# Performance work log

Hardware: AMD Instinct MI355X
Metric: run time of the kernel (lower is better)

Reference implementation:

```python
"""Hybrid decoder residual block (1 layer), causal.

Sub-layer 1 (token mixing): parallel branches on the same normalised, adaLN-modulated input.
  branch A: multi-scale retention (RetNet), chunkwise-recurrent form.
  branch B: dilated sliding-window softmax attention (LongNet mixture of dilations) with rotary,
            head groups (128,1), (512,4), (2048,16), groups combined by softmax denominators.
  One combined input projection feeds all head groups of both mixers; each branch is projected
  to D_MODEL, merged with per-channel sigmoid gates (one per branch), then one output projection.
Sub-layer 2 (channel mixing): gated MLP with a causal depthwise conv (width 3) before the activation.
Every sub-layer: RMSNorm -> adaLN shift/scale -> sub-layer -> RMSNorm -> adaLN gate -> residual add.

Inputs: x (BATCH, SEQ, D_MODEL) f32, c (BATCH, D_MODEL) f32, positions (BATCH, SEQ) int32,
        learned parameters stacked with a leading DEPTH axis.
Output: (BATCH, SEQ, D_MODEL).
"""
import jax, jax.numpy as jnp
from jax import lax
import numpy as np

D_MODEL = 2048
BATCH = 4
SEQ = 8192
DEPTH = 1

RET_HEADS = 8
RET_QK_DIM = 256
RET_V_DIM = 512
RET_CHUNK = 128
ATT_GROUPS = ((128, 1), (512, 4), (2048, 16))
ATT_HEADS_PER_GROUP = 6
ATT_HEAD_DIM = 128
ATT_BLOCK = 128
ROPE_THETA = 10000.0
D_FF = 5632
CONV_WIDTH = 3
NORM_EPS = 1e-6

N_ATT_GROUPS = len(ATT_GROUPS)
RET_QK_W = RET_HEADS * RET_QK_DIM
RET_V_W = RET_HEADS * RET_V_DIM
ATT_HEADS = N_ATT_GROUPS * ATT_HEADS_PER_GROUP
ATT_W = ATT_HEADS * ATT_HEAD_DIM
IN_PROJ_SIZES = (RET_QK_W, RET_QK_W, RET_V_W, RET_V_W, ATT_W, ATT_W, ATT_W)
IN_PROJ_W = sum(IN_PROJ_SIZES)
N_BRANCHES = 2


def rms_norm(x, gain):
    xf = x.astype(jnp.float32)
    y = xf * lax.rsqrt(jnp.mean(xf * xf, axis=-1, keepdims=True) + NORM_EPS)
    return (y * gain.astype(jnp.float32)).astype(x.dtype)


def modulate(h, shift, scale):
    return h * (1.0 + scale[:, None, :]) + shift[:, None, :]


def rotary(t, positions):
    d = t.shape[-1]
    inv_freq = ROPE_THETA ** (-jnp.arange(0, d, 2, dtype=jnp.float32) / d)
    ang = positions.astype(jnp.float32)[:, :, None] * inv_freq
    cos = jnp.cos(ang)[:, :, None, :]
    sin = jnp.sin(ang)[:, :, None, :]
    tf = t.astype(jnp.float32)
    t1, t2 = tf[..., : d // 2], tf[..., d // 2:]
    out = jnp.concatenate([t1 * cos - t2 * sin, t2 * cos + t1 * sin], axis=-1)
    return out.astype(t.dtype)


def in_projection(h, w_in):
    proj = h @ w_in
    return jnp.split(proj, list(np.cumsum(IN_PROJ_SIZES)[:-1]), axis=-1)


def retention_chunkwise(q, k, v):
    """Multi-scale retention, chunkwise recurrent form.
    q, k: (B, S, H, dk) (already rotated), v: (B, S, H, dv) -> (B, S, H, dv) float32."""
    B, S, H, dk = q.shape
    dv = v.shape[-1]
    C = RET_CHUNK
    N = S // C
    qf = q.astype(jnp.float32)
    kf = k.astype(jnp.float32) * (dk ** -0.5)
    vf = v.astype(jnp.float32)
    log_gamma = jnp.log1p(-jnp.exp2(-5.0 - jnp.arange(H, dtype=jnp.float32)))
    idx = jnp.arange(C, dtype=jnp.float32)
    dist = idx[:, None] - idx[None, :]
    decay_mat = jnp.where(dist[None] >= 0,
                          jnp.exp(jnp.maximum(dist, 0.0)[None] * log_gamma[:, None, None]), 0.0)
    xi = jnp.exp((idx[None, :] + 1.0) * log_gamma[:, None])
    zeta = jnp.exp((C - 1.0 - idx[None, :]) * log_gamma[:, None])
    gamma_c = jnp.exp(C * log_gamma)

    def to_chunks(t):
        return t.reshape(B, N, C, H, t.shape[-1]).transpose(1, 0, 3, 2, 4)

    def step(state, inp):
        qc, kc, vc = inp
        scores = jnp.einsum('bhid,bhjd->bhij', qc, kc) * decay_mat
        inner = jnp.einsum('bhij,bhjv->bhiv', scores, vc)
        cross = jnp.einsum('bhid,bhdv->bhiv', qc, state) * xi[None, :, :, None]
        new_state = state * gamma_c[None, :, None, None] + jnp.einsum(
            'bhjd,bhjv->bhdv', kc, vc * zeta[None, :, :, None])
        return new_state, inner + cross

    state0 = jnp.zeros((B, H, dk, dv), jnp.float32)
    _, out = lax.scan(step, state0, (to_chunks(qf), to_chunks(kf), to_chunks(vf)))
    return out.transpose(1, 0, 3, 2, 4).reshape(B, S, H, dv)


def dilated_window_attention(q, k, v, window, dilation):
    """Causal dilated sliding-window attention for one head group.
    Query t attends to t, t-r, t-2r, ..., t-window (r = dilation). Keys are gathered by stride:
    the sequence is split into r stride classes, in which the pattern is a contiguous causal band
    of span window/r, swept in blocks of ATT_BLOCK queries against the current and previous block.
    q, k, v: (B, S, H, dh). Returns out (B, S, H, dh) and log softmax denominator (B, S, H)."""
    B, S, H, dh = q.shape
    span = window // dilation
    L = ATT_BLOCK
    assert span <= L
    n = S // dilation
    nb = -(-n // L)
    n_pad = nb * L

    def to_classes(t):
        t = t.reshape(B, n, dilation, H, dh).transpose(0, 2, 3, 1, 4)
        t = jnp.pad(t, ((0, 0), (0, 0), (0, 0), (0, n_pad - n), (0, 0)))
        return t.reshape(B, dilation, H, nb, L, dh)

    def with_prev_block(t):
        prev = jnp.pad(t[:, :, :, :-1], ((0, 0), (0, 0), (0, 0), (1, 0), (0, 0), (0, 0)))
        return jnp.concatenate([prev, t], axis=4)

    qb = to_classes(q)
    kw = with_prev_block(to_classes(k))
    vw = with_prev_block(to_classes(v))
    s = jnp.einsum('brhnqd,brhnkd->brhnqk', qb, kw).astype(jnp.float32) * (dh ** -0.5)
    iq = jnp.arange(L)[:, None]
    ik = jnp.arange(2 * L)[None, :]
    blk = jnp.arange(nb)[:, None, None]
    dist = L + iq - ik
    kpos = blk * L - L + ik
    valid = (dist >= 0) & (dist <= span) & (kpos >= 0)
    s = jnp.where(valid, s, -jnp.inf)
    m = jnp.max(s, axis=-1, keepdims=True)
    p = jnp.exp(s - m)
    denom = jnp.sum(p, axis=-1, keepdims=True)
    o = jnp.einsum('brhnqk,brhnkd->brhnqd', p, vw.astype(jnp.float32)) / denom
    lse = (m + jnp.log(denom))[..., 0]
    o = o.reshape(B, dilation, H, n_pad, dh)[:, :, :, :n].transpose(0, 3, 1, 2, 4).reshape(B, S, H, dh)
    lse = lse.reshape(B, dilation, H, n_pad)[..., :n].transpose(0, 3, 1, 2).reshape(B, S, H)
    return o.astype(q.dtype), lse


def hybrid_mixer(h, positions, w_in, ret_norm_gain, w_ret_out, w_att_out,
                 w_branch_gate, b_branch_gate, w_mix_out):
    B, S, _ = h.shape
    rq, rk, rv, rg, aq, ak, av = in_projection(h, w_in)

    rq = rotary(rq.reshape(B, S, RET_HEADS, RET_QK_DIM), positions)
    rk = rotary(rk.reshape(B, S, RET_HEADS, RET_QK_DIM), positions)
    rv = rv.reshape(B, S, RET_HEADS, RET_V_DIM)
    ret = retention_chunkwise(rq, rk, rv)
    ret = ret * lax.rsqrt(jnp.mean(ret * ret, axis=-1, keepdims=True) + NORM_EPS)
    ret = (ret * ret_norm_gain.astype(jnp.float32)).astype(h.dtype).reshape(B, S, RET_V_W)
    y_ret = (jax.nn.silu(rg) * ret) @ w_ret_out

    aq = rotary(aq.reshape(B, S, ATT_HEADS, ATT_HEAD_DIM), positions)
    ak = rotary(ak.reshape(B, S, ATT_HEADS, ATT_HEAD_DIM), positions)
    av = av.reshape(B, S, ATT_HEADS, ATT_HEAD_DIM)
    outs, lses = [], []
    for g, (window, dilation) in enumerate(ATT_GROUPS):
        sl = slice(g * ATT_HEADS_PER_GROUP, (g + 1) * ATT_HEADS_PER_GROUP)
        o, lse = dilated_window_attention(aq[:, :, sl], ak[:, :, sl], av[:, :, sl], window, dilation)
        outs.append(o)
        lses.append(lse)
    alpha = jax.nn.softmax(jnp.stack(lses, axis=0), axis=0)
    att = jnp.concatenate([outs[g] * alpha[g][..., None].astype(h.dtype) for g in range(N_ATT_GROUPS)],
                          axis=2).reshape(B, S, ATT_W)
    y_att = att @ w_att_out

    gates = jax.nn.sigmoid(h @ w_branch_gate + b_branch_gate)
    g_ret, g_att = jnp.split(gates, N_BRANCHES, axis=-1)
    return (g_ret * y_ret + g_att * y_att) @ w_mix_out


def conv_ffn(h, w_ffn_up, conv_w, conv_b, w_ffn_down):
    S = h.shape[1]
    up = h @ w_ffn_up
    a, b = jnp.split(up, 2, axis=-1)
    a_pad = jnp.pad(a, ((0, 0), (CONV_WIDTH - 1, 0), (0, 0)))
    a_conv = conv_b
    for j in range(CONV_WIDTH):
        start = CONV_WIDTH - 1 - j
        a_conv = a_conv + conv_w[j] * a_pad[:, start:start + S]
    return (jax.nn.gelu(a_conv, approximate=True) * b) @ w_ffn_down


def setup_inputs(seed: int = 0) -> dict:
    key = jax.random.key(seed)
    ks = jax.random.split(key, 20)
    f32 = jnp.float32

    def nrm(k, shape, fan_in, mult=1.0):
        return jax.random.normal(k, shape, f32) * (mult * fan_in ** -0.5)

    def gain(k, shape):
        return 1.0 + 0.05 * jax.random.normal(k, shape, f32)

    return {
        "x": jax.random.normal(ks[0], (BATCH, SEQ, D_MODEL), f32),
        "c": jax.random.normal(ks[1], (BATCH, D_MODEL), f32),
        "positions": jnp.broadcast_to(jnp.arange(SEQ, dtype=jnp.int32)[None, :], (BATCH, SEQ)),
        "w_ada": nrm(ks[2], (DEPTH, D_MODEL, 6 * D_MODEL), D_MODEL, 0.5),
        "b_ada": 0.01 * jax.random.normal(ks[3], (DEPTH, 6 * D_MODEL), f32),
        "g_pre_mix": gain(ks[4], (DEPTH, D_MODEL)),
        "w_in": nrm(ks[5], (DEPTH, D_MODEL, IN_PROJ_W), D_MODEL),
        "ret_norm_gain": gain(ks[6], (DEPTH, RET_HEADS, RET_V_DIM)),
        "w_ret_out": nrm(ks[7], (DEPTH, RET_V_W, D_MODEL), RET_V_W),
        "w_att_out": nrm(ks[8], (DEPTH, ATT_W, D_MODEL), ATT_W),
        "w_branch_gate": nrm(ks[9], (DEPTH, D_MODEL, N_BRANCHES * D_MODEL), D_MODEL),
        "b_branch_gate": 0.01 * jax.random.normal(ks[10], (DEPTH, N_BRANCHES * D_MODEL), f32),
        "w_mix_out": nrm(ks[11], (DEPTH, D_MODEL, D_MODEL), D_MODEL),
        "g_post_mix": gain(ks[12], (DEPTH, D_MODEL)),
        "g_pre_ffn": gain(ks[13], (DEPTH, D_MODEL)),
        "w_ffn_up": nrm(ks[14], (DEPTH, D_MODEL, 2 * D_FF), D_MODEL),
        "conv_w": nrm(ks[15], (DEPTH, CONV_WIDTH, D_FF), CONV_WIDTH),
        "conv_b": 0.01 * jax.random.normal(ks[16], (DEPTH, D_FF), f32),
        "w_ffn_down": nrm(ks[17], (DEPTH, D_FF, D_MODEL), D_FF),
        "g_post_ffn": gain(ks[18], (DEPTH, D_MODEL)),
    }


def reference(x, c, positions, w_ada, b_ada, g_pre_mix, w_in, ret_norm_gain, w_ret_out, w_att_out,
              w_branch_gate, b_branch_gate, w_mix_out, g_post_mix, g_pre_ffn, w_ffn_up, conv_w,
              conv_b, w_ffn_down, g_post_ffn):
    cond = jax.nn.silu(c)
    for l in range(DEPTH):
        ada = cond @ w_ada[l] + b_ada[l]
        sh_m, sc_m, gt_m, sh_f, sc_f, gt_f = jnp.split(ada, 6, axis=-1)
        h = modulate(rms_norm(x, g_pre_mix[l]), sh_m, sc_m)
        y = hybrid_mixer(h, positions, w_in[l], ret_norm_gain[l], w_ret_out[l], w_att_out[l],
                         w_branch_gate[l], b_branch_gate[l], w_mix_out[l])
        x = x + gt_m[:, None, :] * rms_norm(y, g_post_mix[l])
        h = modulate(rms_norm(x, g_pre_ffn[l]), sh_f, sc_f)
        y = conv_ffn(h, w_ffn_up[l], conv_w[l], conv_b[l], w_ffn_down[l])
        x = x + gt_f[:, None, :] * rms_norm(y, g_post_ffn[l])
    return x
```

## Files before the change

### kernel.hip

```cpp
#include <hip/hip_runtime.h>
#include <hip/hip_cooperative_groups.h>
#include <cstdio>
#include <cstdint>
namespace cg = cooperative_groups;

#define DI __device__ __forceinline__
#define LAS __attribute__((address_space(3)))
typedef unsigned short bf16_t;
typedef short bf16x8 __attribute__((ext_vector_type(8)));
typedef short s16x4 __attribute__((ext_vector_type(4)));
typedef float f32x4 __attribute__((ext_vector_type(4)));
typedef unsigned u32x4 __attribute__((ext_vector_type(4)));
typedef unsigned u32x2 __attribute__((ext_vector_type(2)));

#ifndef PHMASK
#define PHMASK 0xFFFF
#endif
#ifndef N_LAUNCH_PER_PHASE
#define N_LAUNCH_PER_PHASE 0
#endif

constexpr int T_TOK = 32768, DM = 2048, SEQ = 8192, NB = 4;
constexpr int FF = 5632;
constexpr int LDS_BYTES = 131072;
constexpr size_t MiB = 1u << 20;
constexpr size_t WS_ADA = 0;
constexpr size_t WS_LSE = 1 * MiB;
constexpr size_t WS_RETSS = 4 * MiB;
constexpr size_t WS_WUP = 12 * MiB;
constexpr size_t WS_WDOWN = 56 * MiB;
constexpr size_t WS_WIN = 78 * MiB;
constexpr size_t WS_WGATE = 153 * MiB;
constexpr size_t WS_WRET = 169 * MiB;
constexpr size_t WS_WATT = 185 * MiB;
constexpr size_t WS_WMIX = 194 * MiB;
constexpr size_t WS_H = 206 * MiB;
constexpr size_t WS_RQ = 334 * MiB;
constexpr size_t WS_RK = 462 * MiB;
constexpr size_t WS_AQ = 590 * MiB;
constexpr size_t WS_AK = 734 * MiB;
constexpr size_t WS_AV = 878 * MiB;
constexpr size_t WS_GATES = 334 * MiB;
constexpr size_t WS_U = 734 * MiB;
constexpr size_t WS_U2 = 206 * MiB;
constexpr size_t WS_Y = 334 * MiB;
constexpr size_t WS_H2 = 78 * MiB;
constexpr size_t WS_A = 206 * MiB;
constexpr size_t WS_ACT = 558 * MiB;
constexpr size_t WS_Y2 = 78 * MiB;
constexpr size_t WS_END = 1022 * MiB;

struct Params {
    const float *x, *c; const int* pos;
    const float *w_ada, *b_ada, *g_pre_mix, *w_in, *ret_gain, *w_ret_out, *w_att_out, *w_gate, *b_gate, *w_mix, *g_post_mix, *g_pre_ffn, *w_up, *conv_w, *conv_b, *w_down, *g_post_ffn;
    float* out; unsigned char* ws; int ph_lo, ph_hi;
};

typedef __bf16 bf16x2_t __attribute__((ext_vector_type(2)));
DI unsigned cvt_pk_bf16(float lo, float hi) { bf16x2_t v = {(__bf16)lo, (__bf16)hi}; return __builtin_bit_cast(unsigned, v); }
DI float bflo(unsigned w) { return __uint_as_float(w << 16); }
DI float bfhi(unsigned w) { return __uint_as_float(w & 0xffff0000u); }
DI float wave_sum(float v) {
#pragma unroll
    for (int o = 1; o < 64; o <<= 1) v += __shfl_xor(v, o);
    return v;
}
DI float sigmoidf_(float v) { return __builtin_amdgcn_rcpf(1.0f + __builtin_amdgcn_exp2f(-1.4426950408889634f * v)); }
DI f32x4 mfma16(bf16x8 a, bf16x8 b, f32x4 c) { return __builtin_amdgcn_mfma_f32_16x16x32_bf16(a, b, c, 0, 0, 0); }
DI s16x4 tr_read(LAS unsigned char* p) { return __builtin_amdgcn_ds_read_tr16_b64_v4i16((LAS s16x4*)p); }
DI bf16x8 tr_read2(LAS unsigned char* p0, LAS unsigned char* p1) { s16x4 lo = tr_read(p0), hi = tr_read(p1); return __builtin_shufflevector(lo, hi, 0, 1, 2, 3, 4, 5, 6, 7); }

namespace pg8 {
constexpr int BM = 256, BK = 64, HALF = 128, HTB = HALF * BK * 2, STAGE_BYTES = 8 * HTB, NXCD = 8, WGM = 8;
DI int lds_byte(int r, int c) { const int st = (r >> 4) * 2 + (c >> 5), rr = r & 15, cc = c & 31, ob = rr * 64 + cc * 2; return st * 1024 + (ob ^ (((ob >> 9) & 1) << 5)); }
DI void stage_rc(int b, int& R, int& C) { const int st = b / 1024, sb = b % 1024, swz = sb ^ (((sb >> 9) & 1) << 5); R = (st >> 1) * 16 + swz / 64; C = (st & 1) * 32 + (swz % 64) / 2; }
struct Unit { int pm, pn; };
struct Gemm { const bf16_t* A; const bf16_t* Bt; int M, N, K; const bf16_t* A1; const bf16_t* Bt1; int K1; };
struct StaticOrder {
    int nM, nN, nwg, G, c, skip_lo, skip_n;
    DI void init(int M, int N, int G_, int c_, int slo = 1 << 30, int sn = 0) { nM = M / BM; nN = N / BM; nwg = nM * nN; G = G_; c = c_; skip_lo = slo; skip_n = sn; }
    DI bool next(int i, Unit& u) const {
        const long L = (long)i * G + c; if (L >= nwg) return false;
        int wgid = (int)L; { const int q = nwg / NXCD, r = nwg % NXCD, xcd = wgid % NXCD, off = wgid / NXCD; wgid = (xcd < r ? xcd * (q + 1) : r * (q + 1) + (xcd - r) * q) + off; }
        const int nig = WGM * nN, gid = wgid / nig, fm = gid * WGM, gsz = (nM - fm) < WGM ? (nM - fm) : WGM;
        u.pm = fm + ((wgid % nig) % gsz); u.pn = (wgid % nig) / gsz; if (u.pn >= skip_lo) u.pn += skip_n; return true;
    }
};

template <int NSEG, class Epi>
DI void gemm_phase(LAS unsigned char* lds, const Gemm g, const StaticOrder& S, const Epi& E) {
    const int tid = threadIdx.x, wid = __builtin_amdgcn_readfirstlane(tid >> 6), lane = tid & 63, wr = wid >> 2, wc = wid & 3, fr = lane & 15, fq = lane >> 4;
    int Rr[2], Cc[2];
#pragma unroll
    for (int i = 0; i < 2; ++i) stage_rc(tid * 16 + i * 8192, Rr[i], Cc[i]);
    const size_t kstep = (size_t)(BK * 2);
    const unsigned ldsw = (unsigned)wid * 1024u;
    const int aoff = lds_byte(wr * 64 + fr, fq * 8), boff = lds_byte(wc * 32 + fr, fq * 8);
#define PG8_SA(b, h) (((b) * 2 + (h)) * HTB)
#define PG8_SB(b, h) ((4 + (b) * 2 + (h)) * HTB)
#define PG8_STAGE(bufoff, gbase, VO) do { _Pragma("unroll") for (int _i = 0; _i < 2; ++_i) \
        __builtin_amdgcn_global_load_lds((const unsigned*)((const char*)(gbase) + VO[_i]), (LAS unsigned*)(lds + (bufoff) + ldsw + _i * 8192), 16, 0, 0); } while (0)
#define PG8_LDA(dst, b, h) do { _Pragma("unroll") for (int m = 0; m < 4; ++m) _Pragma("unroll") for (int k = 0; k < 2; ++k) dst[m][k] = *(const LAS bf16x8*)(lds + PG8_SA(b, h) + aoff + m * 2048 + k * 1024); } while (0)
#define PG8_LDB(dst, b, h) do { _Pragma("unroll") for (int n = 0; n < 2; ++n) _Pragma("unroll") for (int k = 0; k < 2; ++k) dst[n][k] = *(const LAS bf16x8*)(lds + PG8_SB(b, h) + boff + n * 2048 + k * 1024); } while (0)
#define PG8_MMA(ai, bj, At, Bt) do { __builtin_amdgcn_s_setprio(1); _Pragma("unroll") for (int m = 0; m < 4; ++m) _Pragma("unroll") for (int n = 0; n < 2; ++n) _Pragma("unroll") for (int k = 0; k < 2; ++k) \
        acc[ai][bj][m][n] = __builtin_amdgcn_mfma_f32_16x16x32_bf16(Bt[n][k], At[m][k], acc[ai][bj][m][n], 0, 0, 0); __builtin_amdgcn_s_setprio(0); } while (0)
#define PG8_WAIT_V(n) asm volatile("s_waitcnt vmcnt(" #n ")" ::: "memory")
#define PG8_WAIT_L(n) asm volatile("s_waitcnt lgkmcnt(" #n ")" ::: "memory")
#define PG8_BAR __builtin_amdgcn_s_barrier()
#define PG8_SCHED __builtin_amdgcn_sched_barrier(0)
    Unit cur, nxt; int ti = 0, seg = 0;
    if (!S.next(0, cur)) return;
    f32x4 acc[2][2][4][2];
#pragma unroll
    for (int a = 0; a < 2; ++a)
#pragma unroll
        for (int b = 0; b < 2; ++b)
#pragma unroll
            for (int m = 0; m < 4; ++m)
#pragma unroll
                for (int n = 0; n < 2; ++n) acc[a][b][m][n] = (f32x4){0.f, 0.f, 0.f, 0.f};
    bf16x8 At[4][2], B0[2][2], B1[2][2];
    int Kc = g.K;
    unsigned voffC[2];
#pragma unroll
    for (int i = 0; i < 2; ++i) voffC[i] = (unsigned)(Rr[i] * Kc + Cc[i]) * 2u;
    size_t hstepC = (size_t)HALF * Kc * 2;
    const char* cA = (const char*)g.A + (size_t)cur.pm * 2 * hstepC; const char* cB = (const char*)g.Bt + (size_t)cur.pn * 2 * hstepC;
    PG8_STAGE(PG8_SB(0, 0), cB, voffC); PG8_STAGE(PG8_SA(0, 0), cA, voffC); PG8_STAGE(PG8_SB(0, 1), cB + hstepC, voffC); PG8_STAGE(PG8_SA(0, 1), cA + hstepC, voffC);
    if (wr == 1) PG8_BAR;
    PG8_WAIT_V(4); PG8_BAR;
    PG8_STAGE(PG8_SB(1, 0), cB + kstep, voffC); PG8_STAGE(PG8_SA(1, 0), cA + kstep, voffC); PG8_STAGE(PG8_SB(1, 1), cB + hstepC + kstep, voffC);
    PG8_WAIT_V(6); PG8_BAR;
    for (;;) {
        bool has_next; int nseg = 0;
        if (NSEG > 1 && seg + 1 < NSEG) { has_next = true; nxt = cur; nseg = seg + 1; }
        else has_next = S.next(ti + 1, nxt);
        int Kn = Kc; const char* nA = cA; const char* nB = cB;
        if (has_next) { Kn = (NSEG > 1 && nseg == 1) ? g.K1 : g.K;
            nA = (const char*)((NSEG > 1 && nseg == 1) ? g.A1 : g.A) + (size_t)nxt.pm * 256 * Kn * 2; nB = (const char*)((NSEG > 1 && nseg == 1) ? g.Bt1 : g.Bt) + (size_t)nxt.pn * 256 * Kn * 2; }
        unsigned voffN[2];
#pragma unroll
        for (int i = 0; i < 2; ++i) voffN[i] = (NSEG > 1) ? (unsigned)(Rr[i] * Kn + Cc[i]) * 2u : voffC[i];
        const size_t hstepN = (NSEG > 1) ? (size_t)HALF * Kn * 2 : hstepC;
        const int nt = Kc / BK;
        for (int t = 0; t < nt; t += 2) {
            const bool last = (t == nt - 2);
            const char* a1 = cA + (size_t)(t + 1) * kstep;
            const char* a2 = last ? nA : cA + (size_t)(t + 2) * kstep; const char* b2 = last ? nB : cB + (size_t)(t + 2) * kstep;
            const char* a3 = a2 + kstep; const char* b3 = b2 + kstep;
            unsigned v2[2]; v2[0] = (NSEG > 1 && last) ? voffN[0] : voffC[0]; v2[1] = (NSEG > 1 && last) ? voffN[1] : voffC[1];
            const size_t h2 = (NSEG > 1 && last) ? hstepN : hstepC;
            PG8_LDB(B0, 0, 0); PG8_SCHED; PG8_LDA(At, 0, 0); PG8_STAGE(PG8_SA(1, 1), a1 + hstepC, voffC);
            PG8_WAIT_L(8); PG8_BAR; PG8_WAIT_L(0); PG8_MMA(0, 0, At, B0); PG8_BAR; PG8_SCHED;
            PG8_LDB(B1, 0, 1); PG8_STAGE(PG8_SB(0, 0), b2, v2);
            PG8_BAR; PG8_WAIT_L(0); PG8_MMA(0, 1, At, B1); PG8_BAR;
            PG8_LDA(At, 0, 1); PG8_STAGE(PG8_SA(0, 0), a2, v2);
            PG8_BAR; PG8_WAIT_L(0); PG8_MMA(1, 0, At, B0); PG8_BAR; PG8_SCHED;
            PG8_STAGE(PG8_SB(0, 1), b2 + h2, v2);
            PG8_WAIT_V(6); PG8_BAR; PG8_MMA(1, 1, At, B1); PG8_BAR;
            PG8_LDB(B0, 1, 0); PG8_SCHED; PG8_LDA(At, 1, 0); PG8_STAGE(PG8_SA(0, 1), a2 + h2, v2);
            PG8_WAIT_L(8); PG8_BAR; PG8_WAIT_L(0); PG8_MMA(0, 0, At, B0); PG8_BAR; PG8_SCHED;
            PG8_LDB(B1, 1, 1); PG8_STAGE(PG8_SB(1, 0), b3, v2);
            PG8_BAR; PG8_WAIT_L(0); PG8_MMA(0, 1, At, B1); PG8_BAR;
            PG8_LDA(At, 1, 1); PG8_STAGE(PG8_SA(1, 0), a3, v2);
            PG8_BAR; PG8_WAIT_L(0); PG8_MMA(1, 0, At, B0); PG8_BAR; PG8_SCHED;
            PG8_STAGE(PG8_SB(1, 1), b3 + h2, v2);
            PG8_WAIT_V(6); PG8_BAR; PG8_MMA(1, 1, At, B1); PG8_BAR;
        }
        if constexpr (NSEG > 1) { if (seg + 1 < NSEG) E.mid(acc, cur, wr, wc, fr, fq); else E(acc, cur, wr, wc, fr, fq); }
        else E(acc, cur, wr, wc, fr, fq);
        if (!has_next) break;
        if (NSEG == 1 || nseg == 0) {
#pragma unroll
            for (int a = 0; a < 2; ++a)
#pragma unroll
                for (int b = 0; b < 2; ++b)
#pragma unroll
                    for (int m = 0; m < 4; ++m)
#pragma unroll
                        for (int n = 0; n < 2; ++n) acc[a][b][m][n] = (f32x4){0.f, 0.f, 0.f, 0.f};
            ++ti;
        }
        cur = nxt; cA = nA; cB = nB; seg = nseg;
        if (NSEG > 1) { Kc = Kn; voffC[0] = voffN[0]; voffC[1] = voffN[1]; hstepC = hstepN; }
    }
    PG8_WAIT_V(0);
    if (wr == 0) PG8_BAR;
    PG8_BAR;
#undef PG8_SA
#undef PG8_SB
#undef PG8_STAGE
#undef PG8_LDA
#undef PG8_LDB
#undef PG8_MMA
#undef PG8_WAIT_V
#undef PG8_WAIT_L
#undef PG8_BAR
#undef PG8_SCHED
}
}
using pg8::Unit;
typedef f32x4 AccT[2][2][4][2];

DI u32x4 pack8(const f32x4& v0, const f32x4& v1) { u32x4 w; w.x = cvt_pk_bf16(v0[0], v0[1]); w.y = cvt_pk_bf16(v0[2], v0[3]); w.z = cvt_pk_bf16(v1[0], v1[1]); w.w = cvt_pk_bf16(v1[2], v1[3]); return w; }

struct EpiStoreBf16 {
    bf16_t* O; int ld;
    DI void operator()(const AccT& acc, const Unit& u, int wr, int wc, int fr, int fq) const {
        const int row0 = u.pm * 256 + wr * 64 + fr, col0 = u.pn * 256 + wc * 32 + 8 * fq;
#pragma unroll
        for (int ai = 0; ai < 2; ++ai)
#pragma unroll
            for (int m = 0; m < 4; ++m) { bf16_t* rowp = O + (size_t)(row0 + ai * 128 + m * 16) * ld + col0;
#pragma unroll
                for (int bj = 0; bj < 2; ++bj) *(u32x4*)(rowp + bj * 128) = pack8(acc[ai][bj][m][0], acc[ai][bj][m][1]); }
    }
};

template <int HD>
DI void rope_store(const AccT& acc, int rowbase, const int* pos, bf16_t* dst, int ld, int c1, int half, int ibase, float scale) {
    float invf[2][4];
#pragma unroll
    for (int n = 0; n < 2; ++n)
#pragma unroll
        for (int j = 0; j < 4; ++j) invf[n][j] = exp2f(-(float)(ibase + 4 * n + j) * (2.0f / HD) * 13.287712379549449f);
#pragma unroll
    for (int ai = 0; ai < 2; ++ai)
#pragma unroll
        for (int m = 0; m < 4; ++m) {
            const int row = rowbase + ai * 128 + m * 16; const float ps = (float)pos[row];
            f32x4 o1[2], o2[2];
#pragma unroll
            for (int n = 0; n < 2; ++n)
#pragma unroll
                for (int j = 0; j < 4; ++j) {
                    const float ang = ps * invf[n][j]; const float rev = __builtin_amdgcn_fractf(ang * 0.15915494309189535f);
                    const float sn = __builtin_amdgcn_sinf(rev), cs = __builtin_amdgcn_cosf(rev);
                    const float t1 = acc[ai][0][m][n][j], t2 = acc[ai][1][m][n][j];
                    o1[n][j] = (t1 * cs - t2 * sn) * scale; o2[n][j] = (t2 * cs + t1 * sn) * scale;
                }
            bf16_t* rowp = dst + (size_t)row * ld + c1;
            *(u32x4*)rowp = pack8(o1[0], o1[1]); *(u32x4*)(rowp + half) = pack8(o2[0], o2[1]);
        }
}

struct EpiInProj {
    bf16_t *rq, *rk, *rv, *aq, *ak, *av; const int* pos;
    DI void operator()(const AccT& acc, const Unit& u, int wr, int wc, int fr, int fq) const {
        const int pn = u.pn, rowbase = u.pm * 256 + wr * 64 + fr;
        if (pn < 16) {
            bf16_t* dst = pn < 8 ? rq : rk; const float scale = pn < 8 ? 1.0f : 0.0625f;
            rope_store<256>(acc, rowbase, pos, dst, 2048, 256 * (pn & 7) + 32 * wc + 8 * fq, 128, 32 * wc + 8 * fq, scale);
        } else if (pn < 32) {
            const int col0 = (pn - 16) * 256 + wc * 32 + 8 * fq;
#pragma unroll
            for (int ai = 0; ai < 2; ++ai)
#pragma unroll
                for (int m = 0; m < 4; ++m) { bf16_t* rowp = rv + (size_t)(rowbase + ai * 128 + m * 16) * 4096 + col0;
#pragma unroll
                    for (int bj = 0; bj < 2; ++bj) *(u32x4*)(rowp + bj * 128) = pack8(acc[ai][bj][m][0], acc[ai][bj][m][1]); }
        } else if (pn < 66) {
            const int q9 = pn - 48; bf16_t* dst = q9 < 9 ? aq : ak; const int t9 = q9 < 9 ? q9 : q9 - 9;
            const int head = 2 * t9 + (wc >> 1), ib = 32 * (wc & 1) + 8 * fq;
            rope_store<128>(acc, rowbase, pos, dst, 2304, head * 128 + ib, 64, ib, 1.0f);
        } else {
            const int col0 = (pn - 66) * 256 + wc * 32 + 8 * fq;
#pragma unroll
            for (int ai = 0; ai < 2; ++ai)
#pragma unroll
                for (int m = 0; m < 4; ++m) { bf16_t* rowp = av + (size_t)(rowbase + ai * 128 + m * 16) * 2304 + col0;
#pragma unroll
                    for (int bj = 0; bj < 2; ++bj) *(u32x4*)(rowp + bj * 128) = pack8(acc[ai][bj][m][0], acc[ai][bj][m][1]); }
        }
    }
};

struct EpiRetGate {
    bf16_t* ret; const float* retss; const float* gain;
    DI void operator()(const AccT& acc, const Unit& u, int wr, int wc, int fr, int fq) const {
        const int rowbase = u.pm * 256 + wr * 64 + fr, head = u.pn >> 1;
#pragma unroll
        for (int ai = 0; ai < 2; ++ai)
#pragma unroll
            for (int m = 0; m < 4; ++m) {
                const int row = rowbase + ai * 128 + m * 16;
                const f32x4 s0 = *(const f32x4*)(retss + ((size_t)row * 8 + head) * 8), s1 = *(const f32x4*)(retss + ((size_t)row * 8 + head) * 8 + 4);
                const float ss = ((s0[0] + s0[1]) + (s0[2] + s0[3])) + ((s1[0] + s1[1]) + (s1[2] + s1[3]));
                const float rs = __builtin_amdgcn_rsqf(ss * (1.0f / 512.0f) + 1e-6f);
#pragma unroll
                for (int bj = 0; bj < 2; ++bj) {
                    const int col = u.pn * 256 + bj * 128 + wc * 32 + 8 * fq;
                    bf16_t* pr = ret + (size_t)row * 4096 + col;
                    const u32x4 rr = *(const u32x4*)pr; const f32x4 g0 = *(const f32x4*)(gain + col), g1 = *(const f32x4*)(gain + col + 4);
                    const float rf[8] = {bflo(rr.x), bfhi(rr.x), bflo(rr.y), bfhi(rr.y), bflo(rr.z), bfhi(rr.z), bflo(rr.w), bfhi(rr.w)};
                    f32x4 o0, o1;
#pragma unroll
                    for (int j = 0; j < 4; ++j) {
                        const float a0 = acc[ai][bj][m][0][j], a1 = acc[ai][bj][m][1][j];
                        o0[j] = a0 * sigmoidf_(a0) * (rf[j] * rs * g0[j]); o1[j] = a1 * sigmoidf_(a1) * (rf[4 + j] * rs * g1[j]);
                    }
                    *(u32x4*)pr = pack8(o0, o1);
                }
            }
    }
};

struct EpiGates {
    bf16_t* O; const float* bias;
    DI void operator()(const AccT& acc, const Unit& u, int wr, int wc, int fr, int fq) const {
        const int rowbase = u.pm * 256 + wr * 64 + fr;
#pragma unroll
        for (int bj = 0; bj < 2; ++bj) {
            const int col = u.pn * 256 + bj * 128 + wc * 32 + 8 * fq;
            const f32x4 b0 = *(const f32x4*)(bias + col), b1 = *(const f32x4*)(bias + col + 4);
#pragma unroll
            for (int ai = 0; ai < 2; ++ai)
#pragma unroll
                for (int m = 0; m < 4; ++m) {
                    f32x4 o0, o1;
#pragma unroll
                    for (int j = 0; j < 4; ++j) { o0[j] = sigmoidf_(acc[ai][bj][m][0][j] + b0[j]); o1[j] = sigmoidf_(acc[ai][bj][m][1][j] + b1[j]); }
                    *(u32x4*)(O + (size_t)(rowbase + ai * 128 + m * 16) * 4096 + col) = pack8(o0, o1);
                }
        }
    }
};

struct EpiYMerge {
    const bf16_t* gates; bf16_t* U2;
    DI void mid(AccT& acc, const Unit& u, int wr, int wc, int fr, int fq) const {
        const int rowbase = u.pm * 256 + wr * 64 + fr;
#pragma unroll
        for (int ai = 0; ai < 2; ++ai)
#pragma unroll
            for (int m = 0; m < 4; ++m) {
                const int row = rowbase + ai * 128 + m * 16;
#pragma unroll
                for (int bj = 0; bj < 2; ++bj) {
                    const int col = u.pn * 256 + bj * 128 + wc * 32 + 8 * fq;
                    const u32x4 gr = *(const u32x4*)(gates + (size_t)row * 4096 + col), ga = *(const u32x4*)(gates + (size_t)row * 4096 + 2048 + col);
                    const float r[8] = {bflo(gr.x), bfhi(gr.x), bflo(gr.y), bfhi(gr.y), bflo(gr.z), bfhi(gr.z), bflo(gr.w), bfhi(gr.w)};
                    const float a[8] = {bflo(ga.x), bfhi(ga.x), bflo(ga.y), bfhi(ga.y), bflo(ga.z), bfhi(ga.z), bflo(ga.w), bfhi(ga.w)};
#pragma unroll
                    for (int j = 0; j < 4; ++j) { acc[ai][bj][m][0][j] *= r[j] * __builtin_amdgcn_rcpf(fmaxf(a[j], 1e-30f)); acc[ai][bj][m][1][j] *= r[4 + j] * __builtin_amdgcn_rcpf(fmaxf(a[4 + j], 1e-30f)); }
                }
            }
    }
    DI void operator()(const AccT& acc, const Unit& u, int wr, int wc, int fr, int fq) const {
        const int rowbase = u.pm * 256 + wr * 64 + fr;
#pragma unroll
        for (int ai = 0; ai < 2; ++ai)
#pragma unroll
            for (int m = 0; m < 4; ++m) {
                const int row = rowbase + ai * 128 + m * 16;
#pragma unroll
                for (int bj = 0; bj < 2; ++bj) {
                    const int col = u.pn * 256 + bj * 128 + wc * 32 + 8 * fq;
                    const u32x4 gg = *(const u32x4*)(gates + (size_t)row * 4096 + 2048 + col);
                    f32x4 o0 = acc[ai][bj][m][0], o1 = acc[ai][bj][m][1];
                    o0[0] *= bflo(gg.x); o0[1] *= bfhi(gg.x); o0[2] *= bflo(gg.y); o0[3] *= bfhi(gg.y);
                    o1[0] *= bflo(gg.z); o1[1] *= bfhi(gg.z); o1[2] *= bflo(gg.w); o1[3] *= bfhi(gg.w);
                    *(u32x4*)(U2 + (size_t)row * 2048 + col) = pack8(o0, o1);
                }
            }
    }
};

DI float gelu_tanh(float v) {
    const float uu = 0.7978845608028654f * (v + 0.044715f * v * v * v);
    const float e = __builtin_amdgcn_exp2f(2.8853900817779268f * uu);
    return v - v * __builtin_amdgcn_rcpf(e + 1.0f);
}
struct EpiConvAct {
    const bf16_t* A; bf16_t* ACT; const float* conv_w; const float* conv_b;
    DI void operator()(const AccT& acc, const Unit& u, int wr, int wc, int fr, int fq) const {
        const int rowbase = u.pm * 256 + wr * 64 + fr;
#pragma unroll
        for (int bj = 0; bj < 2; ++bj) {
            const int col = u.pn * 256 + bj * 128 + wc * 32 + 8 * fq;
            float w0[8], w1[8], w2[8], cb[8];
#pragma unroll
            for (int e = 0; e < 8; ++e) { w0[e] = conv_w[col + e]; w1[e] = conv_w[FF + col + e]; w2[e] = conv_w[2 * FF + col + e]; cb[e] = conv_b[col + e]; }
#pragma unroll
            for (int ai = 0; ai < 2; ++ai)
#pragma unroll
                for (int m = 0; m < 4; ++m) {
                    const int row = rowbase + ai * 128 + m * 16; const int s = row & (SEQ - 1);
                    const bf16_t* pa = A + (size_t)row * FF + col;
                    const u32x4 z = {0u, 0u, 0u, 0u};
                    const u32x4 a0 = *(const u32x4*)pa;
                    const u32x4 a1 = s >= 1 ? *(const u32x4*)(pa - FF) : z;
                    const u32x4 a2 = s >= 2 ? *(const u32x4*)(pa - 2 * FF) : z;
                    const float f0[8] = {bflo(a0.x), bfhi(a0.x), bflo(a0.y), bfhi(a0.y), bflo(a0.z), bfhi(a0.z), bflo(a0.w), bfhi(a0.w)};
                    const float f1[8] = {bflo(a1.x), bfhi(a1.x), bflo(a1.y), bfhi(a1.y), bflo(a1.z), bfhi(a1.z), bflo(a1.w), bfhi(a1.w)};
                    const float f2[8] = {bflo(a2.x), bfhi(a2.x), bflo(a2.y), bfhi(a2.y), bflo(a2.z), bfhi(a2.z), bflo(a2.w), bfhi(a2.w)};
                    f32x4 o0, o1;
#pragma unroll
                    for (int j = 0; j < 4; ++j) {
                        const float c0 = cb[j] + w0[j] * f0[j] + w1[j] * f1[j] + w2[j] * f2[j];
                        const float c1 = cb[4 + j] + w0[4 + j] * f0[4 + j] + w1[4 + j] * f1[4 + j] + w2[4 + j] * f2[4 + j];
                        o0[j] = gelu_tanh(c0) * acc[ai][bj][m][0][j]; o1[j] = gelu_tanh(c1) * acc[ai][bj][m][1][j];
                    }
                    *(u32x4*)(ACT + (size_t)row * FF + col) = pack8(o0, o1);
                }
        }
    }
};

DI int invperm32(int c) { return 16 * ((c >> 2) & 1) + 4 * (c >> 3) + (c & 3); }
DI int slot_std(int c) { return (c & ~31) | invperm32(c & 31); }
DI int slot_win(int c) {
    if (c >= 12288 && c < 16896) { const int tc = c & 255, hh = tc >> 7, bj = (tc >> 6) & 1, i64 = tc & 63, x = 64 * hh + i64; return (c & ~255) + 128 * bj + (x & ~31) + invperm32(x & 31); }
    return slot_std(c);
}
DI void transpose_item(const float* W, int K, int N, bf16_t* WT, int mode, LAS float* scr, int item, int lane) {
    const int nblk = N / 32, kb = item / nblk, nb = item % nblk, k0 = 64 * kb, n0 = 32 * nb;
#pragma unroll 8
    for (int i = 0; i < 32; ++i) { const int kk = 2 * i + (lane >> 5); scr[kk * 33 + (lane & 31)] = W[(size_t)(k0 + kk) * N + n0 + (lane & 31)]; }
    asm volatile("s_waitcnt lgkmcnt(0)" ::: "memory");
    const int c = lane & 7;
#pragma unroll
    for (int j = 0; j < 4; ++j) { const int n = (lane >> 3) + 8 * j; const LAS float* s = scr + (8 * c) * 33 + n;
        u32x4 o; o.x = cvt_pk_bf16(s[0 * 33], s[1 * 33]); o.y = cvt_pk_bf16(s[2 * 33], s[3 * 33]); o.z = cvt_pk_bf16(s[4 * 33], s[5 * 33]); o.w = cvt_pk_bf16(s[6 * 33], s[7 * 33]);
        const int drow = mode ? slot_win(n0 + n) : slot_std(n0 + n);
        *(u32x4*)(WT + (size_t)drow * K + k0 + 8 * c) = o; }
    asm volatile("s_waitcnt lgkmcnt(0)" ::: "memory");
}

DI void phase0(const Params& p, LAS unsigned char* lds) {
    const int tid = threadIdx.x, lane = tid & 63, wave = tid >> 6;
    LAS float* sc = (LAS float*)lds;
    LAS float* red = sc + 8192;
    float* ada = (float*)(p.ws + WS_ADA);
    for (int i = tid; i < 8192; i += 512) { const float v = p.c[i]; sc[i] = v / (1.0f + __expf(-v)); }
    __syncthreads();
    for (int cb = blockIdx.x; cb < 256; cb += gridDim.x) {
        if (lane < 48) {
            float a0 = 0.f, a1 = 0.f, a2 = 0.f, a3 = 0.f;
            const float* wp = p.w_ada + (size_t)(256 * wave) * 12288 + 48 * cb + lane;
#pragma unroll 8
            for (int k = 0; k < 256; ++k) { const float wv = wp[(size_t)k * 12288]; const int kk = 256 * wave + k;
                a0 += sc[kk] * wv; a1 += sc[2048 + kk] * wv; a2 += sc[4096 + kk] * wv; a3 += sc[6144 + kk] * wv; }
            red[(wave * 4 + 0) * 48 + lane] = a0; red[(wave * 4 + 1) * 48 + lane] = a1; red[(wave * 4 + 2) * 48 + lane] = a2; red[(wave * 4 + 3) * 48 + lane] = a3;
        }
        __syncthreads();
        if (tid < 192) { const int b = tid / 48, l = tid % 48; float s = 0.f;
#pragma unroll
            for (int w = 0; w < 8; ++w) s += red[(w * 4 + b) * 48 + l];
            ada[b * 12288 + 48 * cb + l] = s + p.b_ada[48 * cb + l]; }
        __syncthreads();
    }
    LAS float* scr = (LAS float*)(lds + 40960 + wave * 8448);
    const int gw = blockIdx.x * 8 + wave, NGW = gridDim.x * 8;
    constexpr int I_IN = (2048 / 64) * (19200 / 32), I_GATE = (2048 / 64) * (4096 / 32), I_RET = (4096 / 64) * (2048 / 32), I_ATT = (2304 / 64) * (2048 / 32),
                  I_MIX = (2048 / 64) * (2048 / 32), I_UP = (2048 / 64) * (11264 / 32), I_DOWN = (5632 / 64) * (2048 / 32);
    constexpr int NITEMS = I_IN + I_GATE + I_RET + I_ATT + I_MIX + I_UP + I_DOWN;
    for (int it = gw; it < NITEMS; it += NGW) {
        int r = it;
        if (r < I_IN) { transpose_item(p.w_in, 2048, 19200, (bf16_t*)(p.ws + WS_WIN), 1, scr, r, lane); continue; } r -= I_IN;
        if (r < I_GATE) { transpose_item(p.w_gate, 2048, 4096, (bf16_t*)(p.ws + WS_WGATE), 0, scr, r, lane); continue; } r -= I_GATE;
        if (r < I_RET) { transpose_item(p.w_ret_out, 4096, 2048, (bf16_t*)(p.ws + WS_WRET), 0, scr, r, lane); continue; } r -= I_RET;
        if (r < I_ATT) { transpose_item(p.w_att_out, 2304, 2048, (bf16_t*)(p.ws + WS_WATT), 0, scr, r, lane); continue; } r -= I_ATT;
        if (r < I_MIX) { transpose_item(p.w_mix, 2048, 2048, (bf16_t*)(p.ws + WS_WMIX), 0, scr, r, lane); continue; } r -= I_MIX;
        if (r < I_UP) { transpose_item(p.w_up, 2048, 11264, (bf16_t*)(p.ws + WS_WUP), 0, scr, r, lane); continue; } r -= I_UP;
        transpose_item(p.w_down, 5632, 2048, (bf16_t*)(p.ws + WS_WDOWN), 0, scr, r, lane);
    }
}

DI void phase_h(const Params& p) {
    const int lane = threadIdx.x & 63, wave = threadIdx.x >> 6;
    const float* ada = (const float*)(p.ws + WS_ADA); bf16_t* H = (bf16_t*)(p.ws + WS_H);
    for (int row = blockIdx.x * 8 + wave; row < T_TOK; row += gridDim.x * 8) {
        const float* xr = p.x + (size_t)row * DM; const int b = row / SEQ;
        f32x4 v[4][2]; float ss = 0.f;
#pragma unroll
        for (int it = 0; it < 4; ++it) { const int col = (it * 64 + lane) * 8; v[it][0] = *(const f32x4*)(xr + col); v[it][1] = *(const f32x4*)(xr + col + 4);
#pragma unroll
            for (int j = 0; j < 4; ++j) ss += v[it][0][j] * v[it][0][j] + v[it][1][j] * v[it][1][j]; }
        const float r = 1.0f / sqrtf(wave_sum(ss) * (1.0f / DM) + 1e-6f);
#pragma unroll
        for (int it = 0; it < 4; ++it) { const int col = (it * 64 + lane) * 8;
            f32x4 o[2];
#pragma unroll
            for (int hh = 0; hh < 2; ++hh) { const f32x4 g = *(const f32x4*)(p.g_pre_mix + col + 4 * hh), sh = *(const f32x4*)(ada + b * 12288 + col + 4 * hh), scl = *(const f32x4*)(ada + b * 12288 + 2048 + col + 4 * hh);
#pragma unroll
                for (int j = 0; j < 4; ++j) o[hh][j] = v[it][hh][j] * r * g[j] * (1.0f + scl[j]) + sh[j]; }
            *(u32x4*)(H + (size_t)row * DM + col) = pack8(o[0], o[1]); }
    }
}

DI void phase_postmix(const Params& p) {
    const int lane = threadIdx.x & 63, wave = threadIdx.x >> 6;
    const float* ada = (const float*)(p.ws + WS_ADA); const bf16_t* Y = (const bf16_t*)(p.ws + WS_Y); bf16_t* H2 = (bf16_t*)(p.ws + WS_H2);
    for (int row = blockIdx.x * 8 + wave; row < T_TOK; row += gridDim.x * 8) {
        const int b = row / SEQ; const float* ab = ada + b * 12288;
        f32x4 y[4][2]; float ss = 0.f;
#pragma unroll
        for (int it = 0; it < 4; ++it) { const int col = (it * 64 + lane) * 8; const u32x4 w = *(const u32x4*)(Y + (size_t)row * DM + col);
            y[it][0] = (f32x4){bflo(w.x), bfhi(w.x), bflo(w.y), bfhi(w.y)}; y[it][1] = (f32x4){bflo(w.z), bfhi(w.z), bflo(w.w), bfhi(w.w)};
#pragma unroll
            for (int j = 0; j < 4; ++j) ss += y[it][0][j] * y[it][0][j] + y[it][1][j] * y[it][1][j]; }
        const float ry = 1.0f / sqrtf(wave_sum(ss) * (1.0f / DM) + 1e-6f);
        float s1 = 0.f;
#pragma unroll
        for (int it = 0; it < 4; ++it) { const int col = (it * 64 + lane) * 8;
#pragma unroll
            for (int hh = 0; hh < 2; ++hh) { const f32x4 xv = *(const f32x4*)(p.x + (size_t)row * DM + col + 4 * hh), g = *(const f32x4*)(p.g_post_mix + col + 4 * hh), gt = *(const f32x4*)(ab + 4096 + col + 4 * hh);
                f32x4 o;
#pragma unroll
                for (int j = 0; j < 4; ++j) { o[j] = xv[j] + gt[j] * (y[it][hh][j] * ry * g[j]); s1 += o[j] * o[j]; }
                y[it][hh] = o; *(f32x4*)(p.out + (size_t)row * DM + col + 4 * hh) = o; } }
        const float r1 = 1.0f / sqrtf(wave_sum(s1) * (1.0f / DM) + 1e-6f);
#pragma unroll
        for (int it = 0; it < 4; ++it) { const int col = (it * 64 + lane) * 8; f32x4 o[2];
#pragma unroll
            for (int hh = 0; hh < 2; ++hh) { const f32x4 g = *(const f32x4*)(p.g_pre_ffn + col + 4 * hh), sh = *(const f32x4*)(ab + 6144 + col + 4 * hh), scl = *(const f32x4*)(ab + 8192 + col + 4 * hh);
#pragma unroll
                for (int j = 0; j < 4; ++j) o[hh][j] = y[it][hh][j] * r1 * g[j] * (1.0f + scl[j]) + sh[j]; }
            *(u32x4*)(H2 + (size_t)row * DM + col) = pack8(o[0], o[1]); }
    }
}

DI void phase_final(const Params& p) {
    const int lane = threadIdx.x & 63, wave = threadIdx.x >> 6;
    const float* ada = (const float*)(p.ws + WS_ADA); const bf16_t* Y = (const bf16_t*)(p.ws + WS_Y2);
    for (int row = blockIdx.x * 8 + wave; row < T_TOK; row += gridDim.x * 8) {
        const int b = row / SEQ; const float* ab = ada + b * 12288;
        f32x4 y[4][2]; float ss = 0.f;
#pragma unroll
        for (int it = 0; it < 4; ++it) { const int col = (it * 64 + lane) * 8; const u32x4 w = *(const u32x4*)(Y + (size_t)row * DM + col);
            y[it][0] = (f32x4){bflo(w.x), bfhi(w.x), bflo(w.y), bfhi(w.y)}; y[it][1] = (f32x4){bflo(w.z), bfhi(w.z), bflo(w.w), bfhi(w.w)};
#pragma unroll
            for (int j = 0; j < 4; ++j) ss += y[it][0][j] * y[it][0][j] + y[it][1][j] * y[it][1][j]; }
        const float ry = 1.0f / sqrtf(wave_sum(ss) * (1.0f / DM) + 1e-6f);
#pragma unroll
        for (int it = 0; it < 4; ++it) { const int col = (it * 64 + lane) * 8;
#pragma unroll
            for (int hh = 0; hh < 2; ++hh) { float* po = p.out + (size_t)row * DM + col + 4 * hh; const f32x4 xv = *(const f32x4*)po, g = *(const f32x4*)(p.g_post_ffn + col + 4 * hh), gt = *(const f32x4*)(ab + 10240 + col + 4 * hh);
                f32x4 o;
#pragma unroll
                for (int j = 0; j < 4; ++j) o[j] = xv[j] + gt[j] * (y[it][hh][j] * ry * g[j]);
                *(f32x4*)po = o; } }
    }
}

DI void phase_alpha(const Params& p) {
    bf16_t* att = (bf16_t*)(p.ws + WS_AQ); const float* lse = (const float*)(p.ws + WS_LSE);
    const int lane = threadIdx.x & 63, wave = threadIdx.x >> 6;
    for (int t = blockIdx.x * 8 + wave; t < T_TOK; t += gridDim.x * 8) {
        const float l = lse[(size_t)t * 18 + (lane < 18 ? lane : 0)];
        const int j = lane % 6;
        const float l0 = __shfl(l, j), l1 = __shfl(l, 6 + j), l2 = __shfl(l, 12 + j);
        const float mm = fmaxf(l0, fmaxf(l1, l2)); const float e0 = __expf(l0 - mm), e1 = __expf(l1 - mm), e2 = __expf(l2 - mm);
        const float al_lane = __expf(l - mm) / (e0 + e1 + e2);
        u32x4* row = (u32x4*)(att + (size_t)t * 2304);
        u32x4 w[5];
#pragma unroll
        for (int k = 0; k < 5; ++k) { const int ch = lane + 64 * k; if (ch < 288) w[k] = row[ch]; }
#pragma unroll
        for (int k = 0; k < 5; ++k) { const int ch = lane + 64 * k; const float al = __shfl(al_lane, (ch < 288 ? ch : 0) >> 4);
            if (ch < 288) { u32x4 o;
                o.x = cvt_pk_bf16(bflo(w[k].x) * al, bfhi(w[k].x) * al); o.y = cvt_pk_bf16(bflo(w[k].y) * al, bfhi(w[k].y) * al);
                o.z = cvt_pk_bf16(bflo(w[k].z) * al, bfhi(w[k].z) * al); o.w = cvt_pk_bf16(bflo(w[k].w) * al, bfhi(w[k].w) * al);
                row[ch] = o; } }
    }
}

DI void phase_retention(const Params& p, LAS unsigned char* lds) {
    const int tid = threadIdx.x, lane = tid & 63, w = tid >> 6, fr = lane & 15, fq = lane >> 4;
    LAS unsigned char* Qs = lds; LAS unsigned char* Ks = lds + 33792; LAS unsigned char* Vs = lds + 67584; LAS unsigned char* St = lds + 76800; LAS unsigned char* Ps = lds + 110592;
    LAS float* red = (LAS float*)(lds + 119808);
    const bf16_t* rq = (const bf16_t*)(p.ws + WS_RQ); const bf16_t* rk = (const bf16_t*)(p.ws + WS_RK); bf16_t* rv = (bf16_t*)p.out; float* retss = (float*)(p.ws + WS_RETSS);
    for (int item = blockIdx.x; item < 256; item += gridDim.x) {
        const int q5 = item >> 3, bh = (item & 7) * 4 + (q5 & 3), slice = q5 >> 2, b = bh >> 3, h = bh & 7;
        const float lg = log1pf(-exp2f(-5.0f - (float)h));
        const float gamma_c = expf(64.0f * lg);
        const float xv = expf(-lg * (float)((tid >> 3) + 1));
        const float xo0 = expf(lg * (float)(32 * (w & 1) + fr + 1)), xo1 = expf(lg * (float)(32 * (w & 1) + 16 + fr + 1));
        const size_t tok0 = (size_t)b * SEQ;
        const bf16_t* qbase = rq + tok0 * 2048 + h * 256 + (tid & 31) * 8; const bf16_t* kbase = rk + tok0 * 2048 + h * 256 + (tid & 31) * 8;
        bf16_t* vbase = rv + tok0 * 4096 + h * 512 + slice * 64;
        u32x4 pq[4], pk[4], pv;
        f32x4 Sreg[2][4];
#pragma unroll
        for (int a = 0; a < 2; ++a)
#pragma unroll
            for (int bb = 0; bb < 4; ++bb) Sreg[a][bb] = (f32x4){0.f, 0.f, 0.f, 0.f};
        for (int i = tid; i < 33792 / 16; i += 512) ((LAS u32x4*)St)[i] = (u32x4){0u, 0u, 0u, 0u};
#define RET_LOAD(c) do { _Pragma("unroll") for (int i = 0; i < 4; ++i) { const int row = (tid + 512 * i) >> 5; \
            pq[i] = *(const u32x4*)(qbase + (size_t)(64 * (c) + row) * 2048); pk[i] = *(const u32x4*)(kbase + (size_t)(64 * (c) + row) * 2048); } \
            pv = *(const u32x4*)(vbase + (size_t)(64 * (c) + (tid >> 3)) * 4096 + (tid & 7) * 8); } while (0)
#define RET_STORE() do { _Pragma("unroll") for (int i = 0; i < 4; ++i) { const int e = tid + 512 * i, row = e >> 5, pc = e & 31; \
            *(LAS u32x4*)(Qs + row * 528 + pc * 16) = pq[i]; *(LAS u32x4*)(Ks + row * 528 + pc * 16) = pk[i]; } \
            { u32x4 o; o.x = cvt_pk_bf16(bflo(pv.x) * xv, bfhi(pv.x) * xv); o.y = cvt_pk_bf16(bflo(pv.y) * xv, bfhi(pv.y) * xv); \
              o.z = cvt_pk_bf16(bflo(pv.z) * xv, bfhi(pv.z) * xv); o.w = cvt_pk_bf16(bflo(pv.w) * xv, bfhi(pv.w) * xv); \
              *(LAS u32x4*)(Vs + (tid >> 3) * 144 + (tid & 7) * 16) = o; } } while (0)
        RET_LOAD(0); RET_STORE();
        __syncthreads();
        for (int c = 0; c < 128; ++c) {
            if (c + 1 < 128) RET_LOAD(c + 1);
            {
                const int jt = w >> 1, it0 = (w & 1) * 2;
                f32x4 sa[2] = {(f32x4){0.f, 0.f, 0.f, 0.f}, (f32x4){0.f, 0.f, 0.f, 0.f}};
#pragma unroll
                for (int ks = 0; ks < 8; ++ks) {
                    const bf16x8 kf = *(const LAS bf16x8*)(Ks + (16 * jt + fr) * 528 + (32 * ks + 8 * fq) * 2);
#pragma unroll
                    for (int t = 0; t < 2; ++t) { const bf16x8 qf = *(const LAS bf16x8*)(Qs + (16 * (it0 + t) + fr) * 528 + (32 * ks + 8 * fq) * 2); sa[t] = mfma16(kf, qf, sa[t]); }
                }
#pragma unroll
                for (int t = 0; t < 2; ++t) { const int iq = 16 * (it0 + t) + fr, jk0 = 16 * jt + 4 * fq;
                    u32x2 o; o.x = cvt_pk_bf16(jk0 + 0 <= iq ? sa[t][0] : 0.f, jk0 + 1 <= iq ? sa[t][1] : 0.f); o.y = cvt_pk_bf16(jk0 + 2 <= iq ? sa[t][2] : 0.f, jk0 + 3 <= iq ? sa[t][3] : 0.f);
                    *(LAS u32x2*)(Ps + iq * 144 + jk0 * 2) = o; }
            }
            {
#pragma unroll
                for (int ks = 0; ks < 2; ++ks) {
                    const int j0 = 32 * ks + 8 * fq + (fr >> 2);
                    bf16x8 kt[2], vf[4];
#pragma unroll
                    for (int dd = 0; dd < 2; ++dd) { LAS unsigned char* a0 = Ks + j0 * 528 + (16 * (2 * w + dd) + 4 * (fr & 3)) * 2; kt[dd] = tr_read2(a0, a0 + 4 * 528); }
#pragma unroll
                    for (int vt = 0; vt < 4; ++vt) { LAS unsigned char* a0 = Vs + j0 * 144 + (16 * vt + 4 * (fr & 3)) * 2; vf[vt] = tr_read2(a0, a0 + 4 * 144); }
#pragma unroll
                    for (int dd = 0; dd < 2; ++dd)
#pragma unroll
                        for (int vt = 0; vt < 4; ++vt) Sreg[dd][vt] = mfma16(kt[dd], vf[vt], Sreg[dd][vt]);
                }
#pragma unroll
                for (int dd = 0; dd < 2; ++dd)
#pragma unroll
                    for (int vt = 0; vt < 4; ++vt) Sreg[dd][vt] *= gamma_c;
            }
            __syncthreads();
            {
                const int vt = w >> 1, it0 = (w & 1) * 2;
                f32x4 oa[2] = {(f32x4){0.f, 0.f, 0.f, 0.f}, (f32x4){0.f, 0.f, 0.f, 0.f}};
#pragma unroll
                for (int ks = 0; ks < 8; ++ks) {
                    const bf16x8 sf = *(const LAS bf16x8*)(St + (16 * vt + fr) * 528 + (32 * ks + 8 * fq) * 2);
#pragma unroll
                    for (int t = 0; t < 2; ++t) { const bf16x8 qf = *(const LAS bf16x8*)(Qs + (16 * (it0 + t) + fr) * 528 + (32 * ks + 8 * fq) * 2); oa[t] = mfma16(sf, qf, oa[t]); }
                }
#pragma unroll
                for (int ks = 0; ks < 2; ++ks) {
                    const int j0 = 32 * ks + 8 * fq + (fr >> 2);
                    LAS unsigned char* a0 = Vs + j0 * 144 + (16 * vt + 4 * (fr & 3)) * 2; const bf16x8 vf = tr_read2(a0, a0 + 4 * 144);
#pragma unroll
                    for (int t = 0; t < 2; ++t) { const bf16x8 pf = *(const LAS bf16x8*)(Ps + (16 * (it0 + t) + fr) * 144 + (32 * ks + 8 * fq) * 2); oa[t] = mfma16(vf, pf, oa[t]); }
                }
#pragma unroll
                for (int t = 0; t < 2; ++t) { const int iq = 16 * (it0 + t) + fr; oa[t] *= (t == 0 ? xo0 : xo1);
                    u32x2 o; o.x = cvt_pk_bf16(oa[t][0], oa[t][1]); o.y = cvt_pk_bf16(oa[t][2], oa[t][3]);
                    *(u32x2*)(vbase + (size_t)(64 * c + iq) * 4096 + 16 * vt + 4 * fq) = o;
                    float ss = (oa[t][0] * oa[t][0] + oa[t][1] * oa[t][1]) + (oa[t][2] * oa[t][2] + oa[t][3] * oa[t][3]);
                    ss += __shfl_xor(ss, 16); ss += __shfl_xor(ss, 32);
                    if (fq == 0) red[iq * 4 + vt] = ss; }
            }
            __syncthreads();
#pragma unroll
            for (int dd = 0; dd < 2; ++dd)
#pragma unroll
                for (int vt = 0; vt < 4; ++vt) { u32x2 o; o.x = cvt_pk_bf16(Sreg[dd][vt][0], Sreg[dd][vt][1]); o.y = cvt_pk_bf16(Sreg[dd][vt][2], Sreg[dd][vt][3]);
                    *(LAS u32x2*)(St + (16 * vt + fr) * 528 + (16 * (2 * w + dd) + 4 * fq) * 2) = o; }
            if (c + 1 < 128) RET_STORE();
            if (tid < 64) retss[((tok0 + 64 * c + tid) * 8 + h) * 8 + slice] = (red[tid * 4 + 0] + red[tid * 4 + 1]) + (red[tid * 4 + 2] + red[tid * 4 + 3]);
            __syncthreads();
        }
#undef RET_LOAD
#undef RET_STORE
    }
}

DI void phase_attention(const Params& p, LAS unsigned char* lds) {
    const int tid = threadIdx.x, lane = tid & 63, w = tid >> 6, fr = lane & 15, fq = lane >> 4;
    LAS unsigned char* Ks = lds; LAS unsigned char* Vs = lds + 52224; LAS unsigned char* Ps = lds + 104448;
    LAS float* mx = (LAS float*)(lds + 130048); LAS float* sm = mx + 128;
    bf16_t* aq = (bf16_t*)(p.ws + WS_AQ); const bf16_t* ak = (const bf16_t*)(p.ws + WS_AK); const bf16_t* av = (const bf16_t*)(p.ws + WS_AV); float* lse = (float*)(p.ws + WS_LSE);
    for (int item = blockIdx.x; item < 9216; item += gridDim.x) {
        const int hf = item & 1; int rest = item >> 1; const int cbk = rest & 63; rest >>= 6; const int head = rest % 18, b = rest / 18;
        const int g = head / 6, rsh = 2 * g, r = 1 << rsh, cls = cbk & (r - 1), nb = cbk >> rsh;
        const int pq0 = nb * 128 + 64 * hf, pk0 = pq0 - 128;
        const size_t tokb = (size_t)b * SEQ;
#pragma unroll
        for (int i = 0; i < 6; ++i) { const int e = tid + 512 * i, row = e >> 4, pc = e & 15; const int pk = pk0 + row; const bool valid = pk >= 0;
            const size_t off = (tokb + (size_t)(valid ? pk : 0) * r + cls) * 2304 + head * 128 + pc * 8;
            u32x4 kv = *(const u32x4*)(ak + off), vv = *(const u32x4*)(av + off);
            if (!valid) { kv = (u32x4){0u, 0u, 0u, 0u}; vv = kv; }
            *(LAS u32x4*)(Ks + row * 272 + pc * 16) = kv; *(LAS u32x4*)(Vs + row * 272 + pc * 16) = vv; }
        const int qt = w & 3, kh = w >> 2, qq = 16 * qt + fr;
        bf16x8 qf[4];
        { const bf16_t* qp = aq + (tokb + (size_t)(pq0 + qq) * r + cls) * 2304 + head * 128 + 8 * fq;
#pragma unroll
          for (int ks = 0; ks < 4; ++ks) qf[ks] = *(const bf16x8*)(qp + 32 * ks); }
        __syncthreads();
        f32x4 sa[6];
#pragma unroll
        for (int kt = 0; kt < 6; ++kt) { sa[kt] = (f32x4){0.f, 0.f, 0.f, 0.f};
#pragma unroll
            for (int ks = 0; ks < 4; ++ks) { const bf16x8 kf = *(const LAS bf16x8*)(Ks + (96 * kh + 16 * kt + fr) * 272 + (32 * ks + 8 * fq) * 2); sa[kt] = mfma16(kf, qf[ks], sa[kt]); } }
        const float sc2 = 0.08838834764831845f * 1.4426950408889634f;
        float mloc = -INFINITY;
#pragma unroll
        for (int kt = 0; kt < 6; ++kt)
#pragma unroll
            for (int j = 0; j < 4; ++j) { const int kk = 96 * kh + 16 * kt + 4 * fq + j; const bool valid = (kk >= qq) && (kk <= qq + 128) && (pk0 + kk >= 0);
                const float s = valid ? sa[kt][j] * sc2 : -INFINITY; sa[kt][j] = s; mloc = fmaxf(mloc, s); }
        mloc = fmaxf(mloc, __shfl_xor(mloc, 16)); mloc = fmaxf(mloc, __shfl_xor(mloc, 32));
        if (fq == 0) mx[kh * 64 + qq] = mloc;
        __syncthreads();
        const float mrow = fmaxf(mx[qq], mx[64 + qq]);
        float lsum = 0.f;
#pragma unroll
        for (int kt = 0; kt < 6; ++kt) { f32x4 pv;
#pragma unroll
            for (int j = 0; j < 4; ++j) { pv[j] = __builtin_amdgcn_exp2f(sa[kt][j] - mrow); lsum += pv[j]; }
            u32x2 o; o.x = cvt_pk_bf16(pv[0], pv[1]); o.y = cvt_pk_bf16(pv[2], pv[3]);
            *(LAS u32x2*)(Ps + qq * 400 + (96 * kh + 16 * kt + 4 * fq) * 2) = o; }
        lsum += __shfl_xor(lsum, 16); lsum += __shfl_xor(lsum, 32);
        if (fq == 0) sm[kh * 64 + qq] = lsum;
        __syncthreads();
        f32x4 oa[4];
#pragma unroll
        for (int t = 0; t < 4; ++t) oa[t] = (f32x4){0.f, 0.f, 0.f, 0.f};
#pragma unroll
        for (int ks = 0; ks < 6; ++ks) {
            const int j0 = 32 * ks + 8 * fq + (fr >> 2);
            LAS unsigned char* a0 = Vs + j0 * 272 + (16 * w + 4 * (fr & 3)) * 2; const bf16x8 vf = tr_read2(a0, a0 + 4 * 272);
#pragma unroll
            for (int t = 0; t < 4; ++t) { const bf16x8 pf = *(const LAS bf16x8*)(Ps + (16 * t + fr) * 400 + (32 * ks + 8 * fq) * 2); oa[t] = mfma16(vf, pf, oa[t]); }
        }
#pragma unroll
        for (int t = 0; t < 4; ++t) { const int q2 = 16 * t + fr; const float l = sm[q2] + sm[64 + q2], inv = 1.0f / l;
            const size_t tok = tokb + (size_t)(pq0 + q2) * r + cls;
            u32x2 o; o.x = cvt_pk_bf16(oa[t][0] * inv, oa[t][1] * inv); o.y = cvt_pk_bf16(oa[t][2] * inv, oa[t][3] * inv);
            *(u32x2*)(aq + tok * 2304 + head * 128 + 16 * w + 4 * fq) = o;
            if (w == 0 && fq == 0) lse[tok * 18 + head] = fmaxf(mx[q2], mx[64 + q2]) * 0.6931471805599453f + logf(l); }
        __syncthreads();
    }
}


constexpr size_t WS_BAR = 700000;
DI void grid_barrier(unsigned* bar, unsigned& nbar) {
    asm volatile("s_waitcnt vmcnt(0)" ::: "memory");
    __syncthreads();
    if (threadIdx.x == 0) {
        __builtin_amdgcn_fence(__ATOMIC_RELEASE, "agent");
        asm volatile("s_waitcnt vmcnt(0)" ::: "memory");
        const unsigned target = (nbar + 1u) * gridDim.x;
        __hip_atomic_fetch_add(bar, 1u, __ATOMIC_RELAXED, __HIP_MEMORY_SCOPE_AGENT);
        while (__hip_atomic_load(bar, __ATOMIC_RELAXED, __HIP_MEMORY_SCOPE_AGENT) < target) __builtin_amdgcn_s_sleep(1);
        __builtin_amdgcn_fence(__ATOMIC_ACQUIRE, "agent");
        asm volatile("s_waitcnt vmcnt(0)" ::: "memory");
    }
    __syncthreads();
    ++nbar;
}

constexpr int N_PHASES = 13;
__global__ void __launch_bounds__(512, 2) mega(Params p) {
    extern __shared__ __attribute__((aligned(16))) unsigned char shm[];
    LAS unsigned char* lds = (LAS unsigned char*)shm;
    unsigned char* ws = p.ws;
    const int G = gridDim.x, c = blockIdx.x;
    unsigned* bar = (unsigned*)(ws + WS_BAR); unsigned nbar = 0;
    if (p.ph_lo <= 0 && 0 < p.ph_hi) {
        if (0 > p.ph_lo) grid_barrier(bar, nbar);

#if (PHMASK >> 0) & 1
            phase0(p, lds);
#endif
    }
    if (p.ph_lo <= 1 && 1 < p.ph_hi) {
        if (1 > p.ph_lo) cg::this_grid().sync();

#if (PHMASK >> 1) & 1
            phase_h(p);
#endif
    }
    if (p.ph_lo <= 2 && 2 < p.ph_hi) {
        if (2 > p.ph_lo) grid_barrier(bar, nbar);

#if (PHMASK >> 2) & 1
            pg8::Gemm g{(const bf16_t*)(ws + WS_H), (const bf16_t*)(ws + WS_WIN), T_TOK, 59 * 256, 2048, nullptr, nullptr, 0}; pg8::StaticOrder S; S.init(T_TOK, 59 * 256, G, c, 32, 16);
            EpiInProj E{(bf16_t*)(ws + WS_RQ), (bf16_t*)(ws + WS_RK), (bf16_t*)p.out, (bf16_t*)(ws + WS_AQ), (bf16_t*)(ws + WS_AK), (bf16_t*)(ws + WS_AV), p.pos};
            pg8::gemm_phase<1>(lds, g, S, E);
#endif
    }
    if (p.ph_lo <= 3 && 3 < p.ph_hi) {
        if (3 > p.ph_lo) grid_barrier(bar, nbar);

#if (PHMASK >> 3) & 1
            phase_retention(p, lds); __syncthreads();
#endif
#if (PHMASK >> 13) & 1
            phase_attention(p, lds);
#endif
    }
    if (p.ph_lo <= 4 && 4 < p.ph_hi) {
        if (4 > p.ph_lo) grid_barrier(bar, nbar);

#if (PHMASK >> 4) & 1
            { pg8::Gemm g{(const bf16_t*)(ws + WS_H), (const bf16_t*)(ws + WS_WIN) + (size_t)8192 * 2048, T_TOK, 4096, 2048, nullptr, nullptr, 0}; pg8::StaticOrder S; S.init(T_TOK, 4096, G, c);
              EpiRetGate E{(bf16_t*)p.out, (const float*)(ws + WS_RETSS), p.ret_gain}; pg8::gemm_phase<1>(lds, g, S, E); }
#endif
#if (PHMASK >> 14) & 1
            { pg8::Gemm g{(const bf16_t*)(ws + WS_H), (const bf16_t*)(ws + WS_WGATE), T_TOK, 4096, 2048, nullptr, nullptr, 0}; pg8::StaticOrder S; S.init(T_TOK, 4096, G, c);
              EpiGates E{(bf16_t*)(ws + WS_GATES), p.b_gate}; pg8::gemm_phase<1>(lds, g, S, E); }
#endif
#if (PHMASK >> 15) & 1
            phase_alpha(p);
#endif
    }
    if (p.ph_lo <= 5 && 5 < p.ph_hi) {
        if (5 > p.ph_lo) grid_barrier(bar, nbar);

#if (PHMASK >> 5) & 1
            pg8::Gemm g{(const bf16_t*)p.out, (const bf16_t*)(ws + WS_WRET), T_TOK, 2048, 4096, (const bf16_t*)(ws + WS_AQ), (const bf16_t*)(ws + WS_WATT), 2304}; pg8::StaticOrder S; S.init(T_TOK, 2048, G, c);
            EpiYMerge E{(const bf16_t*)(ws + WS_GATES), (bf16_t*)(ws + WS_U2)}; pg8::gemm_phase<2>(lds, g, S, E);
#endif
    }
    if (p.ph_lo <= 7 && 7 < p.ph_hi) {
        if (7 > p.ph_lo) grid_barrier(bar, nbar);

#if (PHMASK >> 7) & 1
            pg8::Gemm g{(const bf16_t*)(ws + WS_U2), (const bf16_t*)(ws + WS_WMIX), T_TOK, 2048, 2048, nullptr, nullptr, 0}; pg8::StaticOrder S; S.init(T_TOK, 2048, G, c);
            EpiStoreBf16 E{(bf16_t*)(ws + WS_Y), 2048}; pg8::gemm_phase<1>(lds, g, S, E);
#endif
    }
    if (p.ph_lo <= 8 && 8 < p.ph_hi) {
        if (8 > p.ph_lo) grid_barrier(bar, nbar);

#if (PHMASK >> 8) & 1
            phase_postmix(p);
#endif
    }
    if (p.ph_lo <= 9 && 9 < p.ph_hi) {
        if (9 > p.ph_lo) grid_barrier(bar, nbar);

#if (PHMASK >> 9) & 1
            pg8::Gemm g{(const bf16_t*)(ws + WS_H2), (const bf16_t*)(ws + WS_WUP), T_TOK, FF, 2048, nullptr, nullptr, 0}; pg8::StaticOrder S; S.init(T_TOK, FF, G, c);
            EpiStoreBf16 E{(bf16_t*)(ws + WS_A), FF}; pg8::gemm_phase<1>(lds, g, S, E);
#endif
    }
    if (p.ph_lo <= 10 && 10 < p.ph_hi) {
        if (10 > p.ph_lo) grid_barrier(bar, nbar);

#if (PHMASK >> 10) & 1
            pg8::Gemm g{(const bf16_t*)(ws + WS_H2), (const bf16_t*)(ws + WS_WUP) + (size_t)FF * 2048, T_TOK, FF, 2048, nullptr, nullptr, 0}; pg8::StaticOrder S; S.init(T_TOK, FF, G, c);
            EpiConvAct E{(const bf16_t*)(ws + WS_A), (bf16_t*)(ws + WS_ACT), p.conv_w, p.conv_b}; pg8::gemm_phase<1>(lds, g, S, E);
#endif
    }
    if (p.ph_lo <= 11 && 11 < p.ph_hi) {
        if (11 > p.ph_lo) grid_barrier(bar, nbar);

#if (PHMASK >> 11) & 1
            pg8::Gemm g{(const bf16_t*)(ws + WS_ACT), (const bf16_t*)(ws + WS_WDOWN), T_TOK, 2048, FF, nullptr, nullptr, 0}; pg8::StaticOrder S; S.init(T_TOK, 2048, G, c);
            EpiStoreBf16 E{(bf16_t*)(ws + WS_Y2), 2048}; pg8::gemm_phase<1>(lds, g, S, E);
#endif
    }
    if (p.ph_lo <= 12 && 12 < p.ph_hi) {
        if (12 > p.ph_lo) grid_barrier(bar, nbar);

#if (PHMASK >> 12) & 1
            phase_final(p);
#endif
    }
}

extern "C" void kernel_launch(void* const* d_in, const int* in_sizes, int n_in, void* d_out, int out_size, void* d_ws, size_t ws_size, hipStream_t stream) {
    static int grid = 0;
    if (grid == 0) {
        if (n_in != 20 || ws_size < WS_END) { fprintf(stderr, "kernel_launch: unexpected n_in %d or ws_size %zu (need %zu)\n", n_in, ws_size, (size_t)WS_END); grid = -1; return; }
        int dev = 0, cus = 0, per_cu = 0;
        hipGetDevice(&dev); hipDeviceGetAttribute(&cus, hipDeviceAttributeMultiprocessorCount, dev);
        if (hipFuncSetAttribute((const void*)mega, hipFuncAttributeMaxDynamicSharedMemorySize, LDS_BYTES) != hipSuccess) { fprintf(stderr, "kernel_launch: hipFuncSetAttribute failed\n"); grid = -1; return; }
        if (hipOccupancyMaxActiveBlocksPerMultiprocessor(&per_cu, (const void*)mega, 512, LDS_BYTES) != hipSuccess || per_cu < 1) { fprintf(stderr, "kernel_launch: occupancy query says %d\n", per_cu); per_cu = 1; }
        (void)hipGetLastError();
        grid = cus * 1;
    }
    if (grid < 0) return;
    Params p{};
    p.x = (const float*)d_in[0]; p.c = (const float*)d_in[1]; p.pos = (const int*)d_in[2]; p.w_ada = (const float*)d_in[3]; p.b_ada = (const float*)d_in[4]; p.g_pre_mix = (const float*)d_in[5];
    p.w_in = (const float*)d_in[6]; p.ret_gain = (const float*)d_in[7]; p.w_ret_out = (const float*)d_in[8]; p.w_att_out = (const float*)d_in[9]; p.w_gate = (const float*)d_in[10]; p.b_gate = (const float*)d_in[11];
    p.w_mix = (const float*)d_in[12]; p.g_post_mix = (const float*)d_in[13]; p.g_pre_ffn = (const float*)d_in[14]; p.w_up = (const float*)d_in[15]; p.conv_w = (const float*)d_in[16]; p.conv_b = (const float*)d_in[17];
    p.w_down = (const float*)d_in[18]; p.g_post_ffn = (const float*)d_in[19];
    p.out = (float*)d_out; p.ws = (unsigned char*)d_ws;
    if (hipMemsetAsync((char*)d_ws + WS_BAR, 0, 256, stream) != hipSuccess) { fprintf(stderr, "kernel_launch: memset failed\n"); return; }
#if N_LAUNCH_PER_PHASE
    for (int ph = 0; ph < N_PHASES; ++ph) { p.ph_lo = ph; p.ph_hi = ph + 1; hipLaunchKernelGGL(mega, dim3(grid), dim3(512), LDS_BYTES, stream, p); }
#else
    p.ph_lo = 0; p.ph_hi = N_PHASES;
    void* args[] = {&p};
    hipError_t e = hipLaunchCooperativeKernel((const void*)mega, dim3(grid), dim3(512), args, LDS_BYTES, stream);
    if (e != hipSuccess) fprintf(stderr, "cooperative launch failed: %s (grid %d)\n", hipGetErrorString(e), grid);
#endif
}
```

Baseline: 7.726 ms.

## Restructure attention tiles, XCD-aware block remap, and batch epilogue loads

Attention work items now cover a full 128-query block per workgroup (4608 items instead of 9216 half-blocks), with a larger K/V LDS staging area; LDS_BYTES is raised to fit it. Workgroups read their hardware XCD id and remap to an XCD-contiguous logical index, which is used for GEMM tile ordering and retention items so that blocks sharing data sit on the same L2. Several GEMM epilogues (retention gate, Y merge, conv activation, rope) now issue all global loads ahead of the math and replace branches with predication. The aim is less redundant K/V loading, better L2 locality and more latency hiding, at the cost of more registers and LDS, which could lower occupancy.

```diff
diff --git a/kernel.hip b/kernel.hip
--- a/kernel.hip
+++ b/kernel.hip
@@ -22,7 +22,7 @@
 
 constexpr int T_TOK = 32768, DM = 2048, SEQ = 8192, NB = 4;
 constexpr int FF = 5632;
-constexpr int LDS_BYTES = 131072;
+constexpr int LDS_BYTES = 139264;
 constexpr size_t MiB = 1u << 20;
 constexpr size_t WS_ADA = 0;
 constexpr size_t WS_LSE = 1 * MiB;
@@ -219,6 +219,11 @@
 
 template <int HD>
 DI void rope_store(const AccT& acc, int rowbase, const int* pos, bf16_t* dst, int ld, int c1, int half, int ibase, float scale) {
+    int pi[2][4];
+#pragma unroll
+    for (int ai = 0; ai < 2; ++ai)
+#pragma unroll
+        for (int m = 0; m < 4; ++m) pi[ai][m] = pos[rowbase + ai * 128 + m * 16];
     float invf[2][4];
 #pragma unroll
     for (int n = 0; n < 2; ++n)
@@ -228,7 +233,7 @@
     for (int ai = 0; ai < 2; ++ai)
 #pragma unroll
         for (int m = 0; m < 4; ++m) {
-            const int row = rowbase + ai * 128 + m * 16; const float ps = (float)pos[row];
+            const int row = rowbase + ai * 128 + m * 16; const float ps = (float)pi[ai][m];
             f32x4 o1[2], o2[2];
 #pragma unroll
             for (int n = 0; n < 2; ++n)
@@ -278,30 +283,37 @@
 struct EpiRetGate {
     bf16_t* ret; const float* retss; const float* gain;
     DI void operator()(const AccT& acc, const Unit& u, int wr, int wc, int fr, int fq) const {
-        const int rowbase = u.pm * 256 + wr * 64 + fr, head = u.pn >> 1;
-#pragma unroll
-        for (int ai = 0; ai < 2; ++ai)
+        const int rowbase = u.pm * 256 + wr * 64 + fr, head = u.pn >> 1, colb = u.pn * 256 + wc * 32 + 8 * fq;
+        f32x4 gn[2][2];
+#pragma unroll
+        for (int bj = 0; bj < 2; ++bj) { gn[bj][0] = *(const f32x4*)(gain + colb + bj * 128); gn[bj][1] = *(const f32x4*)(gain + colb + bj * 128 + 4); }
+#pragma unroll
+        for (int ai = 0; ai < 2; ++ai) {
+            f32x4 sA[4], sB[4]; u32x4 rr[4][2];
+#pragma unroll
+            for (int m = 0; m < 4; ++m) { const float* ps = retss + ((size_t)(rowbase + ai * 128 + m * 16) * 8 + head) * 8; sA[m] = *(const f32x4*)ps; sB[m] = *(const f32x4*)(ps + 4); }
+#pragma unroll
+            for (int m = 0; m < 4; ++m)
+#pragma unroll
+                for (int bj = 0; bj < 2; ++bj) rr[m][bj] = *(const u32x4*)(ret + (size_t)(rowbase + ai * 128 + m * 16) * 4096 + colb + bj * 128);
 #pragma unroll
             for (int m = 0; m < 4; ++m) {
-                const int row = rowbase + ai * 128 + m * 16;
-                const f32x4 s0 = *(const f32x4*)(retss + ((size_t)row * 8 + head) * 8), s1 = *(const f32x4*)(retss + ((size_t)row * 8 + head) * 8 + 4);
-                const float ss = ((s0[0] + s0[1]) + (s0[2] + s0[3])) + ((s1[0] + s1[1]) + (s1[2] + s1[3]));
-                const float rs = __builtin_amdgcn_rsqf(ss * (1.0f / 512.0f) + 1e-6f);
+                const f32x4 s0 = sA[m], s1 = sB[m];
+                const float rsv = __builtin_amdgcn_rsqf((((s0[0] + s0[1]) + (s0[2] + s0[3])) + ((s1[0] + s1[1]) + (s1[2] + s1[3]))) * (1.0f / 512.0f) + 1e-6f);
 #pragma unroll
                 for (int bj = 0; bj < 2; ++bj) {
-                    const int col = u.pn * 256 + bj * 128 + wc * 32 + 8 * fq;
-                    bf16_t* pr = ret + (size_t)row * 4096 + col;
-                    const u32x4 rr = *(const u32x4*)pr; const f32x4 g0 = *(const f32x4*)(gain + col), g1 = *(const f32x4*)(gain + col + 4);
-                    const float rf[8] = {bflo(rr.x), bfhi(rr.x), bflo(rr.y), bfhi(rr.y), bflo(rr.z), bfhi(rr.z), bflo(rr.w), bfhi(rr.w)};
+                    const u32x4 r4 = rr[m][bj];
+                    const float rf[8] = {bflo(r4.x), bfhi(r4.x), bflo(r4.y), bfhi(r4.y), bflo(r4.z), bfhi(r4.z), bflo(r4.w), bfhi(r4.w)};
                     f32x4 o0, o1;
 #pragma unroll
                     for (int j = 0; j < 4; ++j) {
                         const float a0 = acc[ai][bj][m][0][j], a1 = acc[ai][bj][m][1][j];
-                        o0[j] = a0 * sigmoidf_(a0) * (rf[j] * rs * g0[j]); o1[j] = a1 * sigmoidf_(a1) * (rf[4 + j] * rs * g1[j]);
+                        o0[j] = a0 * sigmoidf_(a0) * (rf[j] * rsv * gn[bj][0][j]); o1[j] = a1 * sigmoidf_(a1) * (rf[4 + j] * rsv * gn[bj][1][j]);
                     }
-                    *(u32x4*)pr = pack8(o0, o1);
+                    *(u32x4*)(ret + (size_t)(rowbase + ai * 128 + m * 16) * 4096 + colb + bj * 128) = pack8(o0, o1);
                 }
             }
+        }
     }
 };
 
@@ -329,40 +341,47 @@
 struct EpiYMerge {
     const bf16_t* gates; bf16_t* U2;
     DI void mid(AccT& acc, const Unit& u, int wr, int wc, int fr, int fq) const {
-        const int rowbase = u.pm * 256 + wr * 64 + fr;
+        const int rowbase = u.pm * 256 + wr * 64 + fr, colb = u.pn * 256 + wc * 32 + 8 * fq;
+#pragma unroll
+        for (int ai = 0; ai < 2; ++ai) {
+            u32x4 gr[4][2], ga[4][2];
+#pragma unroll
+            for (int m = 0; m < 4; ++m)
+#pragma unroll
+                for (int bj = 0; bj < 2; ++bj) { const bf16_t* pg = gates + (size_t)(rowbase + ai * 128 + m * 16) * 4096 + colb + bj * 128; gr[m][bj] = *(const u32x4*)pg; ga[m][bj] = *(const u32x4*)(pg + 2048); }
+#pragma unroll
+            for (int m = 0; m < 4; ++m)
+#pragma unroll
+                for (int bj = 0; bj < 2; ++bj) {
+                    const u32x4 g1 = gr[m][bj], g2 = ga[m][bj];
+                    const float r[8] = {bflo(g1.x), bfhi(g1.x), bflo(g1.y), bfhi(g1.y), bflo(g1.z), bfhi(g1.z), bflo(g1.w), bfhi(g1.w)};
+                    const float a[8] = {bflo(g2.x), bfhi(g2.x), bflo(g2.y), bfhi(g2.y), bflo(g2.z), bfhi(g2.z), bflo(g2.w), bfhi(g2.w)};
+#pragma unroll
+                    for (int j = 0; j < 4; ++j) { acc[ai][bj][m][0][j] *= r[j] * __builtin_amdgcn_rcpf(fmaxf(a[j], 1e-30f)); acc[ai][bj][m][1][j] *= r[4 + j] * __builtin_amdgcn_rcpf(fmaxf(a[4 + j], 1e-30f)); }
+                }
+        }
+    }
+    DI void operator()(const AccT& acc, const Unit& u, int wr, int wc, int fr, int fq) const {
+        const int rowbase = u.pm * 256 + wr * 64 + fr, colb = u.pn * 256 + wc * 32 + 8 * fq;
+        u32x4 gg[2][4][2];
 #pragma unroll
         for (int ai = 0; ai < 2; ++ai)
 #pragma unroll
-            for (int m = 0; m < 4; ++m) {
-                const int row = rowbase + ai * 128 + m * 16;
+            for (int m = 0; m < 4; ++m)
+#pragma unroll
+                for (int bj = 0; bj < 2; ++bj) gg[ai][m][bj] = *(const u32x4*)(gates + (size_t)(rowbase + ai * 128 + m * 16) * 4096 + 2048 + colb + bj * 128);
+#pragma unroll
+        for (int ai = 0; ai < 2; ++ai)
+#pragma unroll
+            for (int m = 0; m < 4; ++m)
 #pragma unroll
                 for (int bj = 0; bj < 2; ++bj) {
-                    const int col = u.pn * 256 + bj * 128 + wc * 32 + 8 * fq;
-                    const u32x4 gr = *(const u32x4*)(gates + (size_t)row * 4096 + col), ga = *(const u32x4*)(gates + (size_t)row * 4096 + 2048 + col);
-                    const float r[8] = {bflo(gr.x), bfhi(gr.x), bflo(gr.y), bfhi(gr.y), bflo(gr.z), bfhi(gr.z), bflo(gr.w), bfhi(gr.w)};
-                    const float a[8] = {bflo(ga.x), bfhi(ga.x), bflo(ga.y), bfhi(ga.y), bflo(ga.z), bfhi(ga.z), bflo(ga.w), bfhi(ga.w)};
-#pragma unroll
-                    for (int j = 0; j < 4; ++j) { acc[ai][bj][m][0][j] *= r[j] * __builtin_amdgcn_rcpf(fmaxf(a[j], 1e-30f)); acc[ai][bj][m][1][j] *= r[4 + j] * __builtin_amdgcn_rcpf(fmaxf(a[4 + j], 1e-30f)); }
-                }
-            }
-    }
-    DI void operator()(const AccT& acc, const Unit& u, int wr, int wc, int fr, int fq) const {
-        const int rowbase = u.pm * 256 + wr * 64 + fr;
-#pragma unroll
-        for (int ai = 0; ai < 2; ++ai)
-#pragma unroll
-            for (int m = 0; m < 4; ++m) {
-                const int row = rowbase + ai * 128 + m * 16;
-#pragma unroll
-                for (int bj = 0; bj < 2; ++bj) {
-                    const int col = u.pn * 256 + bj * 128 + wc * 32 + 8 * fq;
-                    const u32x4 gg = *(const u32x4*)(gates + (size_t)row * 4096 + 2048 + col);
+                    const u32x4 g4 = gg[ai][m][bj];
                     f32x4 o0 = acc[ai][bj][m][0], o1 = acc[ai][bj][m][1];
-                    o0[0] *= bflo(gg.x); o0[1] *= bfhi(gg.x); o0[2] *= bflo(gg.y); o0[3] *= bfhi(gg.y);
-                    o1[0] *= bflo(gg.z); o1[1] *= bfhi(gg.z); o1[2] *= bflo(gg.w); o1[3] *= bfhi(gg.w);
-                    *(u32x4*)(U2 + (size_t)row * 2048 + col) = pack8(o0, o1);
-                }
-            }
+                    o0[0] *= bflo(g4.x); o0[1] *= bfhi(g4.x); o0[2] *= bflo(g4.y); o0[3] *= bfhi(g4.y);
+                    o1[0] *= bflo(g4.z); o1[1] *= bfhi(g4.z); o1[2] *= bflo(g4.w); o1[3] *= bfhi(g4.w);
+                    *(u32x4*)(U2 + (size_t)(rowbase + ai * 128 + m * 16) * 2048 + colb + bj * 128) = pack8(o0, o1);
+                }
     }
 };
 
@@ -378,31 +397,38 @@
 #pragma unroll
         for (int bj = 0; bj < 2; ++bj) {
             const int col = u.pn * 256 + bj * 128 + wc * 32 + 8 * fq;
-            float w0[8], w1[8], w2[8], cb[8];
-#pragma unroll
-            for (int e = 0; e < 8; ++e) { w0[e] = conv_w[col + e]; w1[e] = conv_w[FF + col + e]; w2[e] = conv_w[2 * FF + col + e]; cb[e] = conv_b[col + e]; }
-#pragma unroll
-            for (int ai = 0; ai < 2; ++ai)
-#pragma unroll
-                for (int m = 0; m < 4; ++m) {
-                    const int row = rowbase + ai * 128 + m * 16; const int s = row & (SEQ - 1);
+            f32x4 w0[2], w1[2], w2[2], cb[2];
+#pragma unroll
+            for (int hh = 0; hh < 2; ++hh) { w0[hh] = *(const f32x4*)(conv_w + col + 4 * hh); w1[hh] = *(const f32x4*)(conv_w + FF + col + 4 * hh); w2[hh] = *(const f32x4*)(conv_w + 2 * FF + col + 4 * hh); cb[hh] = *(const f32x4*)(conv_b + col + 4 * hh); }
+#pragma unroll
+            for (int aim = 0; aim < 4; ++aim) { const int ai = aim >> 1, mb = (aim & 1) * 2;
+                u32x4 a0[4], a1[4], a2[4];
+#pragma unroll
+                for (int m = mb; m < mb + 2; ++m) {
+                    const int row = rowbase + ai * 128 + m * 16; const int sq = row & (SEQ - 1);
                     const bf16_t* pa = A + (size_t)row * FF + col;
-                    const u32x4 z = {0u, 0u, 0u, 0u};
-                    const u32x4 a0 = *(const u32x4*)pa;
-                    const u32x4 a1 = s >= 1 ? *(const u32x4*)(pa - FF) : z;
-                    const u32x4 a2 = s >= 2 ? *(const u32x4*)(pa - 2 * FF) : z;
-                    const float f0[8] = {bflo(a0.x), bfhi(a0.x), bflo(a0.y), bfhi(a0.y), bflo(a0.z), bfhi(a0.z), bflo(a0.w), bfhi(a0.w)};
-                    const float f1[8] = {bflo(a1.x), bfhi(a1.x), bflo(a1.y), bfhi(a1.y), bflo(a1.z), bfhi(a1.z), bflo(a1.w), bfhi(a1.w)};
-                    const float f2[8] = {bflo(a2.x), bfhi(a2.x), bflo(a2.y), bfhi(a2.y), bflo(a2.z), bfhi(a2.z), bflo(a2.w), bfhi(a2.w)};
+                    a0[m] = *(const u32x4*)pa;
+                    a1[m] = *(const u32x4*)(pa - (sq >= 1 ? FF : 0));
+                    a2[m] = *(const u32x4*)(pa - (sq >= 2 ? 2 * FF : 0));
+                }
+#pragma unroll
+                for (int m = mb; m < mb + 2; ++m) {
+                    const int row = rowbase + ai * 128 + m * 16; const int sq = row & (SEQ - 1);
+                    const float k1 = sq >= 1 ? 1.0f : 0.0f, k2 = sq >= 2 ? 1.0f : 0.0f;
+                    const u32x4 x0 = a0[m], x1 = a1[m], x2 = a2[m];
+                    const float f0[8] = {bflo(x0.x), bfhi(x0.x), bflo(x0.y), bfhi(x0.y), bflo(x0.z), bfhi(x0.z), bflo(x0.w), bfhi(x0.w)};
+                    const float f1[8] = {bflo(x1.x), bfhi(x1.x), bflo(x1.y), bfhi(x1.y), bflo(x1.z), bfhi(x1.z), bflo(x1.w), bfhi(x1.w)};
+                    const float f2[8] = {bflo(x2.x), bfhi(x2.x), bflo(x2.y), bfhi(x2.y), bflo(x2.z), bfhi(x2.z), bflo(x2.w), bfhi(x2.w)};
                     f32x4 o0, o1;
 #pragma unroll
                     for (int j = 0; j < 4; ++j) {
-                        const float c0 = cb[j] + w0[j] * f0[j] + w1[j] * f1[j] + w2[j] * f2[j];
-                        const float c1 = cb[4 + j] + w0[4 + j] * f0[4 + j] + w1[4 + j] * f1[4 + j] + w2[4 + j] * f2[4 + j];
+                        const float c0 = cb[0][j] + w0[0][j] * f0[j] + k1 * (w1[0][j] * f1[j]) + k2 * (w2[0][j] * f2[j]);
+                        const float c1 = cb[1][j] + w0[1][j] * f0[4 + j] + k1 * (w1[1][j] * f1[4 + j]) + k2 * (w2[1][j] * f2[4 + j]);
                         o0[j] = gelu_tanh(c0) * acc[ai][bj][m][0][j]; o1[j] = gelu_tanh(c1) * acc[ai][bj][m][1][j];
                     }
                     *(u32x4*)(ACT + (size_t)row * FF + col) = pack8(o0, o1);
                 }
+            }
         }
     }
 };
@@ -566,12 +592,12 @@
     }
 }
 
-DI void phase_retention(const Params& p, LAS unsigned char* lds) {
+DI void phase_retention(const Params& p, LAS unsigned char* lds, int cblk) {
     const int tid = threadIdx.x, lane = tid & 63, w = tid >> 6, fr = lane & 15, fq = lane >> 4;
     LAS unsigned char* Qs = lds; LAS unsigned char* Ks = lds + 33792; LAS unsigned char* Vs = lds + 67584; LAS unsigned char* St = lds + 76800; LAS unsigned char* Ps = lds + 110592;
     LAS float* red = (LAS float*)(lds + 119808);
     const bf16_t* rq = (const bf16_t*)(p.ws + WS_RQ); const bf16_t* rk = (const bf16_t*)(p.ws + WS_RK); bf16_t* rv = (bf16_t*)p.out; float* retss = (float*)(p.ws + WS_RETSS);
-    for (int item = blockIdx.x; item < 256; item += gridDim.x) {
+    for (int item = cblk; item < 256; item += gridDim.x) {
         const int q5 = item >> 3, bh = (item & 7) * 4 + (q5 & 3), slice = q5 >> 2, b = bh >> 3, h = bh & 7;
         const float lg = log1pf(-exp2f(-5.0f - (float)h));
         const float gamma_c = expf(64.0f * lg);
@@ -674,72 +700,66 @@
 
 DI void phase_attention(const Params& p, LAS unsigned char* lds) {
     const int tid = threadIdx.x, lane = tid & 63, w = tid >> 6, fr = lane & 15, fq = lane >> 4;
-    LAS unsigned char* Ks = lds; LAS unsigned char* Vs = lds + 52224; LAS unsigned char* Ps = lds + 104448;
-    LAS float* mx = (LAS float*)(lds + 130048); LAS float* sm = mx + 128;
+    LAS unsigned char* Ks = lds; LAS unsigned char* Vs = lds + 69632;
     bf16_t* aq = (bf16_t*)(p.ws + WS_AQ); const bf16_t* ak = (const bf16_t*)(p.ws + WS_AK); const bf16_t* av = (const bf16_t*)(p.ws + WS_AV); float* lse = (float*)(p.ws + WS_LSE);
-    for (int item = blockIdx.x; item < 9216; item += gridDim.x) {
-        const int hf = item & 1; int rest = item >> 1; const int cbk = rest & 63; rest >>= 6; const int head = rest % 18, b = rest / 18;
+    for (int item = blockIdx.x; item < 4608; item += gridDim.x) {
+        int rest = item; const int cbk = rest & 63; rest >>= 6; const int head = rest % 18, b = rest / 18;
         const int g = head / 6, rsh = 2 * g, r = 1 << rsh, cls = cbk & (r - 1), nb = cbk >> rsh;
-        const int pq0 = nb * 128 + 64 * hf, pk0 = pq0 - 128;
+        const int pq0 = nb * 128, pk0 = pq0 - 128;
         const size_t tokb = (size_t)b * SEQ;
 #pragma unroll
-        for (int i = 0; i < 6; ++i) { const int e = tid + 512 * i, row = e >> 4, pc = e & 15; const int pk = pk0 + row; const bool valid = pk >= 0;
+        for (int i = 0; i < 8; ++i) { const int e = tid + 512 * i, row = e >> 4, pc = e & 15; const int pk = pk0 + row; const bool valid = pk >= 0;
             const size_t off = (tokb + (size_t)(valid ? pk : 0) * r + cls) * 2304 + head * 128 + pc * 8;
             u32x4 kv = *(const u32x4*)(ak + off), vv = *(const u32x4*)(av + off);
             if (!valid) { kv = (u32x4){0u, 0u, 0u, 0u}; vv = kv; }
             *(LAS u32x4*)(Ks + row * 272 + pc * 16) = kv; *(LAS u32x4*)(Vs + row * 272 + pc * 16) = vv; }
-        const int qt = w & 3, kh = w >> 2, qq = 16 * qt + fr;
+        const int qq = 16 * w + fr;
+        const size_t tokq = tokb + (size_t)(pq0 + qq) * r + cls;
         bf16x8 qf[4];
-        { const bf16_t* qp = aq + (tokb + (size_t)(pq0 + qq) * r + cls) * 2304 + head * 128 + 8 * fq;
+        { const bf16_t* qp = aq + tokq * 2304 + head * 128 + 8 * fq;
 #pragma unroll
           for (int ks = 0; ks < 4; ++ks) qf[ks] = *(const bf16x8*)(qp + 32 * ks); }
         __syncthreads();
-        f32x4 sa[6];
-#pragma unroll
-        for (int kt = 0; kt < 6; ++kt) { sa[kt] = (f32x4){0.f, 0.f, 0.f, 0.f};
-#pragma unroll
-            for (int ks = 0; ks < 4; ++ks) { const bf16x8 kf = *(const LAS bf16x8*)(Ks + (96 * kh + 16 * kt + fr) * 272 + (32 * ks + 8 * fq) * 2); sa[kt] = mfma16(kf, qf[ks], sa[kt]); } }
+        f32x4 sa[10];
+#pragma unroll
+        for (int kt = 0; kt < 10; ++kt) { sa[kt] = (f32x4){0.f, 0.f, 0.f, 0.f};
+            const int krow = (w + kt < 16 ? 16 * (w + kt) : 240) + fr;
+#pragma unroll
+            for (int ks = 0; ks < 4; ++ks) { const bf16x8 kf = *(const LAS bf16x8*)(Ks + krow * 272 + (32 * ks + 8 * fq) * 2); sa[kt] = mfma16(kf, qf[ks], sa[kt]); } }
         const float sc2 = 0.08838834764831845f * 1.4426950408889634f;
-        float mloc = -INFINITY;
-#pragma unroll
-        for (int kt = 0; kt < 6; ++kt)
-#pragma unroll
-            for (int j = 0; j < 4; ++j) { const int kk = 96 * kh + 16 * kt + 4 * fq + j; const bool valid = (kk >= qq) && (kk <= qq + 128) && (pk0 + kk >= 0);
-                const float s = valid ? sa[kt][j] * sc2 : -INFINITY; sa[kt][j] = s; mloc = fmaxf(mloc, s); }
-        mloc = fmaxf(mloc, __shfl_xor(mloc, 16)); mloc = fmaxf(mloc, __shfl_xor(mloc, 32));
-        if (fq == 0) mx[kh * 64 + qq] = mloc;
+        float mrow = -INFINITY;
+#pragma unroll
+        for (int kt = 0; kt < 10; ++kt)
+#pragma unroll
+            for (int j = 0; j < 4; ++j) { const int kk = 16 * (w + kt) + 4 * fq + j; const bool valid = (kk >= qq) && (kk <= qq + 128) && (pk0 + kk >= 0);
+                const float sv = valid ? sa[kt][j] * sc2 : -INFINITY; sa[kt][j] = sv; mrow = fmaxf(mrow, sv); }
+        mrow = fmaxf(mrow, __shfl_xor(mrow, 16)); mrow = fmaxf(mrow, __shfl_xor(mrow, 32));
+        float lsum = 0.f;
+        bf16x8 pf[5];
+#pragma unroll
+        for (int t = 0; t < 5; ++t) { f32x4 p0, p1;
+#pragma unroll
+            for (int j = 0; j < 4; ++j) { p0[j] = __builtin_amdgcn_exp2f(sa[2 * t][j] - mrow); p1[j] = __builtin_amdgcn_exp2f(sa[2 * t + 1][j] - mrow); lsum += p0[j] + p1[j]; }
+            const u32x4 pk4 = pack8(p0, p1); pf[t] = __builtin_bit_cast(bf16x8, pk4); }
+        lsum += __shfl_xor(lsum, 16); lsum += __shfl_xor(lsum, 32);
+        f32x4 oa[8];
+#pragma unroll
+        for (int dt = 0; dt < 8; ++dt) oa[dt] = (f32x4){0.f, 0.f, 0.f, 0.f};
+#pragma unroll
+        for (int t = 0; t < 5; ++t) {
+            const int k0 = 16 * (w + 2 * t) + 4 * fq + (fr >> 2); const int k1 = (w + 2 * t + 1 < 16) ? k0 + 16 : k0;
+            LAS unsigned char* a0 = Vs + k0 * 272 + (4 * (fr & 3)) * 2; LAS unsigned char* a1 = Vs + k1 * 272 + (4 * (fr & 3)) * 2;
+#pragma unroll
+            for (int dt = 0; dt < 8; ++dt) { const bf16x8 vf = tr_read2(a0 + 32 * dt, a1 + 32 * dt); oa[dt] = mfma16(vf, pf[t], oa[dt]); }
+        }
+        const float inv = __builtin_amdgcn_rcpf(lsum);
+        bf16_t* po = aq + tokq * 2304 + head * 128 + 4 * fq;
+#pragma unroll
+        for (int dt = 0; dt < 8; ++dt) { u32x2 o; o.x = cvt_pk_bf16(oa[dt][0] * inv, oa[dt][1] * inv); o.y = cvt_pk_bf16(oa[dt][2] * inv, oa[dt][3] * inv); *(u32x2*)(po + 16 * dt) = o; }
+        if (fq == 0) lse[tokq * 18 + head] = mrow * 0.6931471805599453f + __logf(lsum);
         __syncthreads();
-        const float mrow = fmaxf(mx[qq], mx[64 + qq]);
-        float lsum = 0.f;
-#pragma unroll
-        for (int kt = 0; kt < 6; ++kt) { f32x4 pv;
-#pragma unroll
-            for (int j = 0; j < 4; ++j) { pv[j] = __builtin_amdgcn_exp2f(sa[kt][j] - mrow); lsum += pv[j]; }
-            u32x2 o; o.x = cvt_pk_bf16(pv[0], pv[1]); o.y = cvt_pk_bf16(pv[2], pv[3]);
-            *(LAS u32x2*)(Ps + qq * 400 + (96 * kh + 16 * kt + 4 * fq) * 2) = o; }
-        lsum += __shfl_xor(lsum, 16); lsum += __shfl_xor(lsum, 32);
-        if (fq == 0) sm[kh * 64 + qq] = lsum;
-        __syncthreads();
-        f32x4 oa[4];
-#pragma unroll
-        for (int t = 0; t < 4; ++t) oa[t] = (f32x4){0.f, 0.f, 0.f, 0.f};
-#pragma unroll
-        for (int ks = 0; ks < 6; ++ks) {
-            const int j0 = 32 * ks + 8 * fq + (fr >> 2);
-            LAS unsigned char* a0 = Vs + j0 * 272 + (16 * w + 4 * (fr & 3)) * 2; const bf16x8 vf = tr_read2(a0, a0 + 4 * 272);
-#pragma unroll
-            for (int t = 0; t < 4; ++t) { const bf16x8 pf = *(const LAS bf16x8*)(Ps + (16 * t + fr) * 400 + (32 * ks + 8 * fq) * 2); oa[t] = mfma16(vf, pf, oa[t]); }
-        }
-#pragma unroll
-        for (int t = 0; t < 4; ++t) { const int q2 = 16 * t + fr; const float l = sm[q2] + sm[64 + q2], inv = 1.0f / l;
-            const size_t tok = tokb + (size_t)(pq0 + q2) * r + cls;
-            u32x2 o; o.x = cvt_pk_bf16(oa[t][0] * inv, oa[t][1] * inv); o.y = cvt_pk_bf16(oa[t][2] * inv, oa[t][3] * inv);
-            *(u32x2*)(aq + tok * 2304 + head * 128 + 16 * w + 4 * fq) = o;
-            if (w == 0 && fq == 0) lse[tok * 18 + head] = fmaxf(mx[q2], mx[64 + q2]) * 0.6931471805599453f + logf(l); }
-        __syncthreads();
-    }
-}
-
+    }
+}
 
 constexpr size_t WS_BAR = 700000;
 DI void grid_barrier(unsigned* bar, unsigned& nbar) {
@@ -765,6 +785,12 @@
     unsigned char* ws = p.ws;
     const int G = gridDim.x, c = blockIdx.x;
     unsigned* bar = (unsigned*)(ws + WS_BAR); unsigned nbar = 0;
+    int c_eff = c; unsigned my_xcd = 0, my_idx = 0;
+    if (p.ph_hi - p.ph_lo > 1) {
+        my_xcd = (unsigned)__builtin_amdgcn_s_getreg((3 << 11) | 20) & 0xFu;
+        if (threadIdx.x == 0) my_idx = __hip_atomic_fetch_add(bar + 64 + 16 * (my_xcd & 7u), 1u, __ATOMIC_RELAXED, __HIP_MEMORY_SCOPE_AGENT);
+        my_idx = (unsigned)__builtin_amdgcn_readfirstlane((int)my_idx);
+    }
     if (p.ph_lo <= 0 && 0 < p.ph_hi) {
         if (0 > p.ph_lo) grid_barrier(bar, nbar);
 
@@ -774,6 +800,17 @@
     }
     if (p.ph_lo <= 1 && 1 < p.ph_hi) {
         if (1 > p.ph_lo) cg::this_grid().sync();
+        if (p.ph_hi - p.ph_lo > 1) {
+            LAS unsigned* cw = (LAS unsigned*)lds;
+            if (threadIdx.x == 0) {
+                bool ok = (G % 8) == 0 && my_xcd < 8u;
+                for (int x = 0; x < 8; ++x) ok = ok && (__hip_atomic_load(bar + 64 + 16 * x, __ATOMIC_RELAXED, __HIP_MEMORY_SCOPE_AGENT) == (unsigned)(G / 8));
+                cw[0] = ok ? (my_idx * 8u + my_xcd) : (unsigned)c;
+            }
+            __syncthreads();
+            c_eff = __builtin_amdgcn_readfirstlane((int)cw[0]);
+            __syncthreads();
+        }
 
 #if (PHMASK >> 1) & 1
             phase_h(p);
@@ -783,7 +820,7 @@
         if (2 > p.ph_lo) grid_barrier(bar, nbar);
 
 #if (PHMASK >> 2) & 1
-            pg8::Gemm g{(const bf16_t*)(ws + WS_H), (const bf16_t*)(ws + WS_WIN), T_TOK, 59 * 256, 2048, nullptr, nullptr, 0}; pg8::StaticOrder S; S.init(T_TOK, 59 * 256, G, c, 32, 16);
+            pg8::Gemm g{(const bf16_t*)(ws + WS_H), (const bf16_t*)(ws + WS_WIN), T_TOK, 59 * 256, 2048, nullptr, nullptr, 0}; pg8::StaticOrder S; S.init(T_TOK, 59 * 256, G, c_eff, 32, 16);
             EpiInProj E{(bf16_t*)(ws + WS_RQ), (bf16_t*)(ws + WS_RK), (bf16_t*)p.out, (bf16_t*)(ws + WS_AQ), (bf16_t*)(ws + WS_AK), (bf16_t*)(ws + WS_AV), p.pos};
             pg8::gemm_phase<1>(lds, g, S, E);
 #endif
@@ -792,7 +829,7 @@
         if (3 > p.ph_lo) grid_barrier(bar, nbar);
 
 #if (PHMASK >> 3) & 1
-            phase_retention(p, lds); __syncthreads();
+            phase_retention(p, lds, c_eff); __syncthreads();
 #endif
 #if (PHMASK >> 13) & 1
             phase_attention(p, lds);
@@ -802,11 +839,11 @@
         if (4 > p.ph_lo) grid_barrier(bar, nbar);
 
 #if (PHMASK >> 4) & 1
-            { pg8::Gemm g{(const bf16_t*)(ws + WS_H), (const bf16_t*)(ws + WS_WIN) + (size_t)8192 * 2048, T_TOK, 4096, 2048, nullptr, nullptr, 0}; pg8::StaticOrder S; S.init(T_TOK, 4096, G, c);
+            { pg8::Gemm g{(const bf16_t*)(ws + WS_H), (const bf16_t*)(ws + WS_WIN) + (size_t)8192 * 2048, T_TOK, 4096, 2048, nullptr, nullptr, 0}; pg8::StaticOrder S; S.init(T_TOK, 4096, G, c_eff);
               EpiRetGate E{(bf16_t*)p.out, (const float*)(ws + WS_RETSS), p.ret_gain}; pg8::gemm_phase<1>(lds, g, S, E); }
 #endif
 #if (PHMASK >> 14) & 1
-            { pg8::Gemm g{(const bf16_t*)(ws + WS_H), (const bf16_t*)(ws + WS_WGATE), T_TOK, 4096, 2048, nullptr, nullptr, 0}; pg8::StaticOrder S; S.init(T_TOK, 4096, G, c);
+            { pg8::Gemm g{(const bf16_t*)(ws + WS_H), (const bf16_t*)(ws + WS_WGATE), T_TOK, 4096, 2048, nullptr, nullptr, 0}; pg8::StaticOrder S; S.init(T_TOK, 4096, G, c_eff);
               EpiGates E{(bf16_t*)(ws + WS_GATES), p.b_gate}; pg8::gemm_phase<1>(lds, g, S, E); }
 #endif
 #if (PHMASK >> 15) & 1
@@ -817,7 +854,7 @@
         if (5 > p.ph_lo) grid_barrier(bar, nbar);
 
 #if (PHMASK >> 5) & 1
-            pg8::Gemm g{(const bf16_t*)p.out, (const bf16_t*)(ws + WS_WRET), T_TOK, 2048, 4096, (const bf16_t*)(ws + WS_AQ), (const bf16_t*)(ws + WS_WATT), 2304}; pg8::StaticOrder S; S.init(T_TOK, 2048, G, c);
+            pg8::Gemm g{(const bf16_t*)p.out, (const bf16_t*)(ws + WS_WRET), T_TOK, 2048, 4096, (const bf16_t*)(ws + WS_AQ), (const bf16_t*)(ws + WS_WATT), 2304}; pg8::StaticOrder S; S.init(T_TOK, 2048, G, c_eff);
             EpiYMerge E{(const bf16_t*)(ws + WS_GATES), (bf16_t*)(ws + WS_U2)}; pg8::gemm_phase<2>(lds, g, S, E);
 #endif
     }
@@ -825,7 +862,7 @@
         if (7 > p.ph_lo) grid_barrier(bar, nbar);
 
 #if (PHMASK >> 7) & 1
-            pg8::Gemm g{(const bf16_t*)(ws + WS_U2), (const bf16_t*)(ws + WS_WMIX), T_TOK, 2048, 2048, nullptr, nullptr, 0}; pg8::StaticOrder S; S.init(T_TOK, 2048, G, c);
+            pg8::Gemm g{(const bf16_t*)(ws + WS_U2), (const bf16_t*)(ws + WS_WMIX), T_TOK, 2048, 2048, nullptr, nullptr, 0}; pg8::StaticOrder S; S.init(T_TOK, 2048, G, c_eff);
             EpiStoreBf16 E{(bf16_t*)(ws + WS_Y), 2048}; pg8::gemm_phase<1>(lds, g, S, E);
 #endif
     }
@@ -840,7 +877,7 @@
         if (9 > p.ph_lo) grid_barrier(bar, nbar);
 
 #if (PHMASK >> 9) & 1
-            pg8::Gemm g{(const bf16_t*)(ws + WS_H2), (const bf16_t*)(ws + WS_WUP), T_TOK, FF, 2048, nullptr, nullptr, 0}; pg8::StaticOrder S; S.init(T_TOK, FF, G, c);
+            pg8::Gemm g{(const bf16_t*)(ws + WS_H2), (const bf16_t*)(ws + WS_WUP), T_TOK, FF, 2048, nullptr, nullptr, 0}; pg8::StaticOrder S; S.init(T_TOK, FF, G, c_eff);
             EpiStoreBf16 E{(bf16_t*)(ws + WS_A), FF}; pg8::gemm_phase<1>(lds, g, S, E);
 #endif
     }
@@ -848,7 +885,7 @@
         if (10 > p.ph_lo) grid_barrier(bar, nbar);
 
 #if (PHMASK >> 10) & 1
-            pg8::Gemm g{(const bf16_t*)(ws + WS_H2), (const bf16_t*)(ws + WS_WUP) + (size_t)FF * 2048, T_TOK, FF, 2048, nullptr, nullptr, 0}; pg8::StaticOrder S; S.init(T_TOK, FF, G, c);
+            pg8::Gemm g{(const bf16_t*)(ws + WS_H2), (const bf16_t*)(ws + WS_WUP) + (size_t)FF * 2048, T_TOK, FF, 2048, nullptr, nullptr, 0}; pg8::StaticOrder S; S.init(T_TOK, FF, G, c_eff);
             EpiConvAct E{(const bf16_t*)(ws + WS_A), (bf16_t*)(ws + WS_ACT), p.conv_w, p.conv_b}; pg8::gemm_phase<1>(lds, g, S, E);
 #endif
     }
@@ -856,7 +893,7 @@
         if (11 > p.ph_lo) grid_barrier(bar, nbar);
 
 #if (PHMASK >> 11) & 1
-            pg8::Gemm g{(const bf16_t*)(ws + WS_ACT), (const bf16_t*)(ws + WS_WDOWN), T_TOK, 2048, FF, nullptr, nullptr, 0}; pg8::StaticOrder S; S.init(T_TOK, 2048, G, c);
+            pg8::Gemm g{(const bf16_t*)(ws + WS_ACT), (const bf16_t*)(ws + WS_WDOWN), T_TOK, 2048, FF, nullptr, nullptr, 0}; pg8::StaticOrder S; S.init(T_TOK, 2048, G, c_eff);
             EpiStoreBf16 E{(bf16_t*)(ws + WS_Y2), 2048}; pg8::gemm_phase<1>(lds, g, S, E);
 #endif
     }
@@ -887,7 +924,7 @@
     p.w_mix = (const float*)d_in[12]; p.g_post_mix = (const float*)d_in[13]; p.g_pre_ffn = (const float*)d_in[14]; p.w_up = (const float*)d_in[15]; p.conv_w = (const float*)d_in[16]; p.conv_b = (const float*)d_in[17];
     p.w_down = (const float*)d_in[18]; p.g_post_ffn = (const float*)d_in[19];
     p.out = (float*)d_out; p.ws = (unsigned char*)d_ws;
-    if (hipMemsetAsync((char*)d_ws + WS_BAR, 0, 256, stream) != hipSuccess) { fprintf(stderr, "kernel_launch: memset failed\n"); return; }
+    if (hipMemsetAsync((char*)d_ws + WS_BAR, 0, 1024, stream) != hipSuccess) { fprintf(stderr, "kernel_launch: memset failed\n"); return; }
 #if N_LAUNCH_PER_PHASE
     for (int ph = 0; ph < N_PHASES; ++ph) { p.ph_lo = ph; p.ph_hi = ph + 1; hipLaunchKernelGGL(mega, dim3(grid), dim3(512), LDS_BYTES, stream, p); }
 #else
```

Result: no change. 7.593 ms (-1.7%).
